# Performance work log

Hardware: AMD Instinct MI355X
Metric: run time of the kernel (lower is better)

Reference implementation:

```python
"""One inference step of a hybrid decoder trunk (DEPTH layers) for two request groups sharing one set of weights.

Each layer: RMSNorm -> ONE combined input projection whose columns are partitioned into
  GLA branch   (q, k, v, SiLU gate path, rank-16 forget-gate code)
  RetNet branch (q, k, v, SiLU gate path)
  two per-channel merge-gate logits (one per branch).
GLA: gated linear attention with data-dependent per-key-channel decay alpha = sigmoid(.)^(1/16).
RetNet: retention with per-head fixed decay gamma_h = 1 - 2^(-5-h) and rotary phase on q/k.
Both run in chunkwise-recurrent form (per-token causal recurrence S_t = diag(a_t) S_{t-1} + k_t v_t^T, o_t = q_t S_t).
Branch outputs: per-head RMSNorm, times SiLU gate, merged by sigmoid gates, ONE output projection, residual add.
Then a per-layer input embedding: h += sigmoid(RMSNorm(h) W_pg) * (p[i] W_pp). Final RMSNorm.

Inputs:
  x_prompt (BATCH, SEQ, D_MODEL), x_sample (DEC_BATCH, DEC_SEQ, D_MODEL)
  state_gla (DEPTH, DEC_BATCH, GLA_HEADS, GLA_DK, GLA_DV)  recurrent GLA state after PAST_LEN tokens
  state_ret (DEPTH, DEC_BATCH, RET_HEADS, RET_DK, RET_DV)  recurrent retention state after PAST_LEN tokens
  p_prompt (DEPTH, BATCH, SEQ, PLE_DIM), p_sample (DEPTH, DEC_BATCH, DEC_SEQ, PLE_DIM)
  weights (stacked over DEPTH) and final norm gain.
Outputs tuple:
  (y_prompt (BATCH, SEQ, D_MODEL),
   y_sample (DEC_BATCH, DEC_SEQ, D_MODEL),
   new_state_gla_prompt (DEPTH, BATCH, GLA_HEADS, GLA_DK, GLA_DV),
   new_state_ret_prompt (DEPTH, BATCH, RET_HEADS, RET_DK, RET_DV),
   new_state_gla_sample (DEPTH, DEC_BATCH, GLA_HEADS, GLA_DK, GLA_DV),
   new_state_ret_sample (DEPTH, DEC_BATCH, RET_HEADS, RET_DK, RET_DV))
"""
import jax, jax.numpy as jnp
from jax import lax
import numpy as np

D_MODEL = 2048
BATCH = 4
SEQ = 2048
DEPTH = 1
DEC_BATCH = 128
DEC_SEQ = 1
PAST_LEN = 16384

PLE_DIM = 256
GLA_HEADS = 4
GLA_DK = D_MODEL // 2 // GLA_HEADS
GLA_DV = D_MODEL // GLA_HEADS
GLA_RANK = 16
GLA_TAU = 16.0
RET_HEADS = 8
RET_DK = D_MODEL // RET_HEADS
RET_DV = D_MODEL // RET_HEADS
ROPE_BASE = 10000.0
CHUNK = 64
EPS = 1e-6

GLA_QK = GLA_HEADS * GLA_DK
GLA_V = GLA_HEADS * GLA_DV
RET_QK = RET_HEADS * RET_DK
RET_V = RET_HEADS * RET_DV
IN_SPLITS = (GLA_QK, GLA_QK, GLA_V, GLA_V, GLA_RANK, RET_QK, RET_QK, RET_V, RET_V, D_MODEL, D_MODEL)
N_IN = GLA_QK * 2 + GLA_V * 2 + GLA_RANK + RET_QK * 2 + RET_V * 2 + D_MODEL * 2


def rmsnorm(x, g=None):
    xf = x.astype(jnp.float32)
    y = xf * lax.rsqrt(jnp.mean(xf * xf, axis=-1, keepdims=True) + EPS)
    if g is not None:
        y = y * g.astype(jnp.float32)
    return y.astype(x.dtype)


def rotary(x, pos):
    half = x.shape[-1] // 2
    inv = 1.0 / (ROPE_BASE ** jnp.linspace(0.0, 1.0, half, dtype=jnp.float32))
    ang = pos[:, None] * inv[None, :]
    cos = jnp.cos(ang)[None, :, None, :]
    sin = jnp.sin(ang)[None, :, None, :]
    xf = x.astype(jnp.float32)
    x1, x2 = xf[..., :half], xf[..., half:]
    return jnp.concatenate([x1 * cos - x2 * sin, x1 * sin + x2 * cos], axis=-1).astype(x.dtype)


def chunked_linear_recurrence(q, k, v, log_a, state):
    """Per-token recurrence S_t = diag(exp(log_a_t)) S_{t-1} + k_t v_t^T, o_t = q_t^T S_t,
    evaluated block-wise (blocks of CHUNK positions) with a scan over blocks.
    q, k: (B, L, H, dk); v: (B, L, H, dv); log_a: (B, L, H, dk) or (B, L, H, 1) (scalar per head);
    state: (B, H, dk, dv). Returns o (B, L, H, dv) and the final state."""
    B, L, H, dk = q.shape
    dv = v.shape[-1]
    da = log_a.shape[-1]
    c = min(CHUNK, L)
    n = -(-L // c)
    pad = n * c - L

    def blocks(t):
        t = jnp.pad(t.astype(jnp.float32), ((0, 0), (0, pad), (0, 0), (0, 0)))
        return t.reshape(B, n, c, H, t.shape[-1]).transpose(1, 0, 3, 2, 4)

    qs, ks, vs, als = blocks(q), blocks(k), blocks(v), blocks(log_a)
    causal = jnp.tril(jnp.ones((c, c), dtype=bool))

    def step(S, blk):
        qc, kc, vc, ac = blk
        b = jnp.cumsum(ac, axis=2)
        diff = jnp.where(causal[:, :, None], b[:, :, :, None, :] - b[:, :, None, :, :], -jnp.inf)
        decay = jnp.exp(diff)
        if da == 1:
            A = jnp.einsum('bhtk,bhsk->bhts', qc, kc) * decay[..., 0]
        else:
            A = jnp.einsum('bhtk,bhsk,bhtsk->bhts', qc, kc, decay)
        o = (jnp.einsum('bhtk,bhkv->bhtv', qc * jnp.exp(b), S)
             + jnp.einsum('bhts,bhsv->bhtv', A, vc))
        b_last = b[:, :, -1:, :]
        S = (jnp.exp(b_last[:, :, 0, :, None]) * S
             + jnp.einsum('bhsk,bhsv->bhkv', kc * jnp.exp(b_last - b), vc))
        return S, o

    S, o = lax.scan(step, state.astype(jnp.float32), (qs, ks, vs, als))
    o = o.transpose(1, 0, 3, 2, 4).reshape(B, n * c, H, dv)[:, :L]
    return o.astype(v.dtype), S.astype(state.dtype)


def hybrid_layer(x, p, pos, st_gla, st_ret, norm_mix, w_in, w_gla_up, b_gla, gla_norm,
                 w_out, norm_ple, w_ple_gate, w_ple_proj):
    B, L, _ = x.shape
    u = rmsnorm(x, norm_mix)
    z = u @ w_in
    offs = np.cumsum(IN_SPLITS)[:-1].tolist()
    q_a, k_a, v_a, g_a, r_a, q_b, k_b, v_b, g_b, m_a, m_b = jnp.split(z, offs, axis=-1)

    q_a = q_a.reshape(B, L, GLA_HEADS, GLA_DK) * (GLA_DK ** -0.5)
    k_a = k_a.reshape(B, L, GLA_HEADS, GLA_DK)
    v_a = v_a.reshape(B, L, GLA_HEADS, GLA_DV)
    log_alpha = jax.nn.log_sigmoid((r_a @ w_gla_up + b_gla).astype(jnp.float32)) / GLA_TAU
    log_alpha = log_alpha.reshape(B, L, GLA_HEADS, GLA_DK)
    o_a, new_gla = chunked_linear_recurrence(q_a, k_a, v_a, log_alpha, st_gla)
    o_a = rmsnorm(o_a, gla_norm).reshape(B, L, GLA_V) * jax.nn.silu(g_a)

    q_b = rotary(q_b.reshape(B, L, RET_HEADS, RET_DK), pos)
    k_b = rotary(k_b.reshape(B, L, RET_HEADS, RET_DK), pos) * (RET_DK ** -0.5)
    v_b = v_b.reshape(B, L, RET_HEADS, RET_DV)
    log_gamma = jnp.log(1.0 - jnp.exp2(-5.0 - jnp.arange(RET_HEADS, dtype=jnp.float32)))
    log_g = jnp.broadcast_to(log_gamma[None, None, :, None], (B, L, RET_HEADS, 1))
    o_b, new_ret = chunked_linear_recurrence(q_b, k_b, v_b, log_g, st_ret)
    o_b = rmsnorm(o_b).reshape(B, L, RET_V) * jax.nn.silu(g_b)

    merged = jax.nn.sigmoid(m_a) * o_a + jax.nn.sigmoid(m_b) * o_b
    h = x + merged @ w_out

    gate = jax.nn.sigmoid(rmsnorm(h, norm_ple) @ w_ple_gate)
    h = h + gate * (p @ w_ple_proj)
    return h, new_gla, new_ret


def setup_inputs(seed: int = 0) -> dict:
    key = jax.random.key(seed)
    ks = jax.random.split(key, 16)

    def nrm(k, shape, s):
        return jax.random.normal(k, shape, jnp.float32) * s

    return {
        'x_prompt': nrm(ks[0], (BATCH, SEQ, D_MODEL), 1.0),
        'x_sample': nrm(ks[1], (DEC_BATCH, DEC_SEQ, D_MODEL), 1.0),
        'state_gla': nrm(ks[2], (DEPTH, DEC_BATCH, GLA_HEADS, GLA_DK, GLA_DV), 0.5),
        'state_ret': nrm(ks[3], (DEPTH, DEC_BATCH, RET_HEADS, RET_DK, RET_DV), 0.5),
        'p_prompt': nrm(ks[4], (DEPTH, BATCH, SEQ, PLE_DIM), 1.0),
        'p_sample': nrm(ks[5], (DEPTH, DEC_BATCH, DEC_SEQ, PLE_DIM), 1.0),
        'norm_mix': 1.0 + nrm(ks[6], (DEPTH, D_MODEL), 0.02),
        'w_in': nrm(ks[7], (DEPTH, D_MODEL, N_IN), D_MODEL ** -0.5),
        'w_gla_up': nrm(ks[8], (DEPTH, GLA_RANK, GLA_QK), GLA_RANK ** -0.5),
        'b_gla': nrm(ks[9], (DEPTH, GLA_QK), 0.1),
        'gla_norm': 1.0 + nrm(ks[10], (DEPTH, GLA_DV), 0.02),
        'w_out': nrm(ks[11], (DEPTH, D_MODEL, D_MODEL), D_MODEL ** -0.5),
        'norm_ple': 1.0 + nrm(ks[12], (DEPTH, D_MODEL), 0.02),
        'w_ple_gate': nrm(ks[13], (DEPTH, D_MODEL, D_MODEL), D_MODEL ** -0.5),
        'w_ple_proj': nrm(ks[14], (DEPTH, PLE_DIM, D_MODEL), PLE_DIM ** -0.5),
        'norm_final': 1.0 + nrm(ks[15], (D_MODEL,), 0.02),
    }


def reference(x_prompt, x_sample, state_gla, state_ret, p_prompt, p_sample, norm_mix, w_in,
              w_gla_up, b_gla, gla_norm, w_out, norm_ple, w_ple_gate, w_ple_proj, norm_final):
    Bp, Lp, _ = x_prompt.shape
    Bs, Ls, _ = x_sample.shape
    pos_prompt = jnp.arange(Lp, dtype=jnp.float32)
    pos_sample = PAST_LEN + jnp.arange(Ls, dtype=jnp.float32)
    hp, hs = x_prompt, x_sample
    gla_p, ret_p, gla_s, ret_s = [], [], [], []
    for i in range(DEPTH):
        lw = (norm_mix[i], w_in[i], w_gla_up[i], b_gla[i], gla_norm[i], w_out[i],
              norm_ple[i], w_ple_gate[i], w_ple_proj[i])
        z_gla = jnp.zeros((Bp, GLA_HEADS, GLA_DK, GLA_DV), x_prompt.dtype)
        z_ret = jnp.zeros((Bp, RET_HEADS, RET_DK, RET_DV), x_prompt.dtype)
        hp, sg, sr = hybrid_layer(hp, p_prompt[i], pos_prompt, z_gla, z_ret, *lw)
        gla_p.append(sg)
        ret_p.append(sr)
        hs, sg, sr = hybrid_layer(hs, p_sample[i], pos_sample, state_gla[i], state_ret[i], *lw)
        gla_s.append(sg)
        ret_s.append(sr)
    y_prompt = rmsnorm(hp, norm_final)
    y_sample = rmsnorm(hs, norm_final)
    return (y_prompt, y_sample, jnp.stack(gla_p), jnp.stack(ret_p), jnp.stack(gla_s), jnp.stack(ret_s))
```

## Files before the change

kernel.hip:

```cpp
#include <hip/hip_runtime.h>
#include <cstdio>
#include <cstdint>
namespace pg8 {
#define PG8_LAS __attribute__((address_space(3)))
typedef unsigned short bf16_t;
typedef short bf16x8 __attribute__((ext_vector_type(8)));
typedef float f32x4 __attribute__((ext_vector_type(4)));
typedef unsigned u32x4 __attribute__((ext_vector_type(4)));
constexpr int BM = 256, BK = 64, HALF = 128, HTB = HALF * BK * 2  , STAGE_BYTES = 8 * HTB, NXCD = 8, WGM = 8;

__host__ __device__ __forceinline__ int lds_byte(int r, int c) { const int st = (r >> 4) * 2 + (c >> 5), rr = r & 15, cc = c & 31, ob = rr * 64 + cc * 2; return st * 1024 + (ob ^ (((ob >> 9) & 1) << 5)); }
__host__ __device__ __forceinline__ void stage_rc(int b, int& R, int& C) { const int st = b / 1024, sb = b % 1024, swz = sb ^ (((sb >> 9) & 1) << 5); R = (st >> 1) * 16 + swz / 64; C = (st & 1) * 32 + (swz % 64) / 2; }
__host__ __device__ __forceinline__ int perm32(int rho) { const int n = rho >> 4, i = rho & 15; return 8 * (i >> 2) + 4 * n + (i & 3); }

struct Unit { int pm, pn; };
struct Gemm { const bf16_t* A; const bf16_t* Bt; int M, N, K; };

struct StaticOrder {
    int nM, nN, nwg, G, c;
    __host__ __device__ void init(int M, int N, int G_, int c_) { nM = M / BM; nN = N / BM; nwg = nM * nN; G = G_; c = c_; }
    __host__ __device__ bool next(int i, Unit& u) const {
        const long L = (long)i * G + c; if (L >= nwg) return false;
        int wgid = (int)L; { const int q = nwg / NXCD, r = nwg % NXCD, xcd = wgid % NXCD, off = wgid / NXCD; wgid = (xcd < r ? xcd * (q + 1) : r * (q + 1) + (xcd - r) * q) + off; }
        const int nig = WGM * nN, gid = wgid / nig, fm = gid * WGM, gsz = (nM - fm) < WGM ? (nM - fm) : WGM;
        u.pm = fm + ((wgid % nig) % gsz); u.pn = (wgid % nig) / gsz; return true;
    }
    __device__ __forceinline__ void a_ready(const Unit&) const {}
    __device__ __forceinline__ void done(const Unit&) const {}
};
__device__ __forceinline__ unsigned cvt_pk_bf16(float lo, float hi) { unsigned r; asm volatile("v_cvt_pk_bf16_f32 %0, %1, %2" : "=v"(r) : "v"(lo), "v"(hi)); return r; }
template <class Epi, class Sched, bool ALIGN_EPI = false, bool SP2 = false>
__device__ __forceinline__ void gemm_phase(PG8_LAS unsigned char* lds, const Gemm g, const Sched& S, const Epi& E) {
    const int tid = threadIdx.x, wid = __builtin_amdgcn_readfirstlane(tid >> 6), lane = tid & 63, wr = wid >> 2, wc = wid & 3, fr = lane & 15, fq = lane >> 4;
    const int K = g.K, nt = K / BK;
    unsigned voffA[2], voffB[2];
#pragma unroll
    for (int i = 0; i < 2; ++i) { int R, C; stage_rc(tid * 16 + i * 8192, R, C); const int Rb = Epi::PERM ? ((R & ~31) + perm32(R & 31)) : R;
        voffA[i] = (unsigned)(R * K + C) * 2u; voffB[i] = (unsigned)(Rb * K + C) * 2u; }
    const size_t kstep = (size_t)(BK * 2);
    const size_t hstep = (size_t)HALF * K * 2;
    const size_t tstep = 2 * hstep;
    const unsigned ldsw = (unsigned)wid * 1024u;
    const int aoff = lds_byte(wr * 64 + fr, fq * 8), boff = lds_byte(wc * 32 + fr, fq * 8);
#define PG8_SA(b, h) (((b) * 2 + (h)) * HTB)
#define PG8_SB(b, h) ((4 + (b) * 2 + (h)) * HTB)
#define PG8_STAGE(bufoff, gbase, voff) do { _Pragma("unroll") for (int _i = 0; _i < 2; ++_i) \
        __builtin_amdgcn_global_load_lds((const unsigned*)((const char*)(gbase) + (voff)[_i]), (PG8_LAS unsigned*)(lds + (bufoff) + ldsw + _i * 8192), 16, 0, 0); } while (0)
#define PG8_LDA(dst, b, h) do { _Pragma("unroll") for (int m = 0; m < 4; ++m) _Pragma("unroll") for (int k = 0; k < 2; ++k) dst[m][k] = *(const PG8_LAS bf16x8*)(lds + PG8_SA(b, h) + aoff + m * 2048 + k * 1024); } while (0)
#define PG8_LDB(dst, b, h) do { _Pragma("unroll") for (int n = 0; n < 2; ++n) _Pragma("unroll") for (int k = 0; k < 2; ++k) dst[n][k] = *(const PG8_LAS bf16x8*)(lds + PG8_SB(b, h) + boff + n * 2048 + k * 1024); } while (0)
#define PG8_MMA(ai, bj, At, Bt) do { __builtin_amdgcn_s_setprio(1); _Pragma("unroll") for (int m = 0; m < 4; ++m) _Pragma("unroll") for (int n = 0; n < 2; ++n) _Pragma("unroll") for (int k = 0; k < 2; ++k) \
        acc[ai][bj][m][n] = __builtin_amdgcn_mfma_f32_16x16x32_bf16(Bt[n][k], At[m][k], acc[ai][bj][m][n], 0, 0, 0); __builtin_amdgcn_s_setprio(0); } while (0)
#define PG8_WAIT_V(n) asm volatile("s_waitcnt vmcnt(" #n ")" ::: "memory")
#define PG8_WAIT_L(n) asm volatile("s_waitcnt lgkmcnt(" #n ")" ::: "memory")
#define PG8_BAR __builtin_amdgcn_s_barrier()
#define PG8_SCHED __builtin_amdgcn_sched_barrier(0)
    Unit cur, nxt; int ui = 0;
    if (!S.next(0, cur)) return;
    f32x4 acc[2][2][4][2];
#pragma unroll
    for (int a = 0; a < 2; ++a)
#pragma unroll
        for (int b = 0; b < 2; ++b)
#pragma unroll
            for (int m = 0; m < 4; ++m)
#pragma unroll
                for (int n = 0; n < 2; ++n) acc[a][b][m][n] = (f32x4){0.f, 0.f, 0.f, 0.f};
    bf16x8 At[4][2], B0[2][2], B1[2][2];
    const char* cA = (const char*)g.A + (size_t)cur.pm * tstep; const char* cB = (const char*)g.Bt + (size_t)cur.pn * tstep;
    S.a_ready(cur);
    if constexpr (SP2) {
        PG8_STAGE(PG8_SB(0, 0), cB, voffB); PG8_STAGE(PG8_SB(0, 1), cB + hstep, voffB); PG8_STAGE(PG8_SA(0, 0), cA, voffA); PG8_STAGE(PG8_SA(0, 1), cA + hstep, voffA);
        if (wr == 1) PG8_BAR;
        PG8_WAIT_V(2); PG8_BAR;
        PG8_STAGE(PG8_SB(1, 0), cB + kstep, voffB); PG8_STAGE(PG8_SA(1, 0), cA + kstep, voffA); PG8_STAGE(PG8_SB(1, 1), cB + hstep + kstep, voffB);
        PG8_WAIT_V(6); PG8_BAR;
    } else {
        PG8_STAGE(PG8_SB(0, 0), cB, voffB); PG8_STAGE(PG8_SA(0, 0), cA, voffA); PG8_STAGE(PG8_SB(0, 1), cB + hstep, voffB); PG8_STAGE(PG8_SA(0, 1), cA + hstep, voffA);
        if (wr == 1) PG8_BAR;
        PG8_WAIT_V(4); PG8_BAR;
        PG8_STAGE(PG8_SB(1, 0), cB + kstep, voffB); PG8_STAGE(PG8_SA(1, 0), cA + kstep, voffA); PG8_STAGE(PG8_SB(1, 1), cB + hstep + kstep, voffB);
        PG8_WAIT_V(6); PG8_BAR;
    }
    for (;;) {
        const bool has_next = S.next(ui + 1, nxt);
        const char* nA = has_next ? (const char*)g.A + (size_t)nxt.pm * tstep : cA; const char* nB = has_next ? (const char*)g.Bt + (size_t)nxt.pn * tstep : cB;
        for (int t = 0; t < nt; t += 2) {
            const bool last = (t == nt - 2);
            const char* a1 = cA + (size_t)(t + 1) * kstep;
            const char* a2 = last ? nA : cA + (size_t)(t + 2) * kstep; const char* b2 = last ? nB : cB + (size_t)(t + 2) * kstep;
            const char* a3 = a2 + kstep; const char* b3 = b2 + kstep;
            if (last && has_next) S.a_ready(nxt);
            if constexpr (SP2) {
            PG8_LDB(B0, 0, 0); PG8_LDB(B1, 0, 1); PG8_SCHED; PG8_LDA(At, 0, 0); PG8_STAGE(PG8_SA(1, 1), a1 + hstep, voffA);
            PG8_WAIT_V(8); PG8_WAIT_L(0); PG8_BAR; PG8_MMA(0, 0, At, B0); PG8_MMA(0, 1, At, B1); PG8_BAR; PG8_SCHED;
            PG8_LDA(At, 0, 1); PG8_STAGE(PG8_SB(0, 0), b2, voffB); PG8_STAGE(PG8_SB(0, 1), b2 + hstep, voffB); PG8_STAGE(PG8_SA(0, 0), a2, voffA);
            PG8_WAIT_V(8); PG8_WAIT_L(0); PG8_BAR; PG8_MMA(1, 0, At, B0); PG8_MMA(1, 1, At, B1); PG8_BAR; PG8_SCHED;
            PG8_LDB(B0, 1, 0); PG8_LDB(B1, 1, 1); PG8_SCHED; PG8_LDA(At, 1, 0); PG8_STAGE(PG8_SA(0, 1), a2 + hstep, voffA);
            PG8_WAIT_V(8); PG8_WAIT_L(0); PG8_BAR; PG8_MMA(0, 0, At, B0); PG8_MMA(0, 1, At, B1); PG8_BAR; PG8_SCHED;
            PG8_LDA(At, 1, 1); PG8_STAGE(PG8_SB(1, 0), b3, voffB); PG8_STAGE(PG8_SB(1, 1), b3 + hstep, voffB); PG8_STAGE(PG8_SA(1, 0), a3, voffA);
            PG8_WAIT_V(8); PG8_WAIT_L(0); PG8_BAR; PG8_MMA(1, 0, At, B0); PG8_MMA(1, 1, At, B1); PG8_BAR; PG8_SCHED;
            } else {
            PG8_LDB(B0, 0, 0); PG8_SCHED; PG8_LDA(At, 0, 0); PG8_STAGE(PG8_SA(1, 1), a1 + hstep, voffA);
            PG8_WAIT_L(8); PG8_BAR; PG8_WAIT_L(0); PG8_MMA(0, 0, At, B0); PG8_BAR; PG8_SCHED;
            PG8_LDB(B1, 0, 1); PG8_STAGE(PG8_SB(0, 0), b2, voffB);
            PG8_BAR; PG8_WAIT_L(0); PG8_MMA(0, 1, At, B1); PG8_BAR;
            PG8_LDA(At, 0, 1); PG8_STAGE(PG8_SA(0, 0), a2, voffA);
            PG8_BAR; PG8_WAIT_L(0); PG8_MMA(1, 0, At, B0); PG8_BAR; PG8_SCHED;
            PG8_STAGE(PG8_SB(0, 1), b2 + hstep, voffB);
            PG8_WAIT_V(6); PG8_BAR; PG8_MMA(1, 1, At, B1); PG8_BAR;
            PG8_LDB(B0, 1, 0); PG8_SCHED; PG8_LDA(At, 1, 0); PG8_STAGE(PG8_SA(0, 1), a2 + hstep, voffA);
            PG8_WAIT_L(8); PG8_BAR; PG8_WAIT_L(0); PG8_MMA(0, 0, At, B0); PG8_BAR; PG8_SCHED;
            PG8_LDB(B1, 1, 1); PG8_STAGE(PG8_SB(1, 0), b3, voffB);
            PG8_BAR; PG8_WAIT_L(0); PG8_MMA(0, 1, At, B1); PG8_BAR;
            PG8_LDA(At, 1, 1); PG8_STAGE(PG8_SA(1, 0), a3, voffA);
            PG8_BAR; PG8_WAIT_L(0); PG8_MMA(1, 0, At, B0); PG8_BAR; PG8_SCHED;
            PG8_STAGE(PG8_SB(1, 1), b3 + hstep, voffB);
            PG8_WAIT_V(6); PG8_BAR; PG8_MMA(1, 1, At, B1); PG8_BAR;
            }
        }
        if constexpr (ALIGN_EPI) { if (wr == 0) PG8_BAR; }
        if constexpr (!Epi::AFTER_DRAIN) { E(acc, cur, wr, wc, fr, fq); S.done(cur); }
        if (!has_next) break;
#pragma unroll
        for (int a = 0; a < 2; ++a)
#pragma unroll
            for (int b = 0; b < 2; ++b)
#pragma unroll
                for (int m = 0; m < 4; ++m)
#pragma unroll
                    for (int n = 0; n < 2; ++n) acc[a][b][m][n] = (f32x4){0.f, 0.f, 0.f, 0.f};
        cur = nxt; cA = nA; cB = nB; ++ui;
        if constexpr (ALIGN_EPI) { if (wr == 1) PG8_BAR; }
    }
    PG8_WAIT_V(0);
    if constexpr (!ALIGN_EPI) { if (wr == 0) PG8_BAR; }
    PG8_BAR;
    if constexpr (Epi::AFTER_DRAIN) { E.fused(acc, cur, wr, wc, fr, fq, lds, wid, lane); S.done(cur); }
#undef PG8_SA
#undef PG8_SB
#undef PG8_STAGE
#undef PG8_LDA
#undef PG8_LDB
#undef PG8_MMA
#undef PG8_WAIT_V
#undef PG8_WAIT_L
#undef PG8_BAR
#undef PG8_SCHED
}
}
namespace pg8 {
struct EpiZ {
    static constexpr bool PERM = true, AFTER_DRAIN = false;
    bf16_t* O; int ldc;
    __device__ __forceinline__ void operator()(const f32x4 (&acc)[2][2][4][2], const Unit& u, int wr, int wc, int fr, int fq) const {
        const int row0 = u.pm * BM + wr * 64 + fr, col0 = u.pn * BM + wc * 32 + 8 * fq;
#pragma unroll
        for (int ai = 0; ai < 2; ++ai)
#pragma unroll
            for (int m = 0; m < 4; ++m) { bf16_t* rowp = O + (size_t)(row0 + ai * HALF + m * 16) * ldc + col0;
#pragma unroll
                for (int bj = 0; bj < 2; ++bj) { const f32x4 v0 = acc[ai][bj][m][0], v1 = acc[ai][bj][m][1];
                    u32x4 w; w.x = cvt_pk_bf16(v0[0], v0[1]); w.y = cvt_pk_bf16(v0[2], v0[3]); w.z = cvt_pk_bf16(v1[0], v1[1]); w.w = cvt_pk_bf16(v1[2], v1[3]);
                    *(u32x4*)(rowp + bj * HALF) = w; } }
    }
};
struct EpiResid {
    static constexpr bool PERM = false, AFTER_DRAIN = false;
    const float* xp; const float* xs; float* H;
    __device__ __forceinline__ void operator()(const f32x4 (&acc)[2][2][4][2], const Unit& u, int wr, int wc, int fr, int fq) const {
        const int row0 = u.pm * BM + wr * 64 + fr, col0 = u.pn * BM + wc * 32 + 4 * fq;
#pragma unroll
        for (int ai = 0; ai < 2; ++ai)
#pragma unroll
            for (int m = 0; m < 4; ++m) { const int r = row0 + ai * HALF + m * 16;
                const float* xr = r < 8192 ? xp + (size_t)r * 2048 : xs + (size_t)(r - 8192) * 2048; const bool real = r < 8320;
                float* hp = H + (size_t)r * 2048 + col0;
#pragma unroll
                for (int bj = 0; bj < 2; ++bj)
#pragma unroll
                    for (int n = 0; n < 2; ++n) { f32x4 xv = (f32x4){0.f, 0.f, 0.f, 0.f}; if (real) xv = *(const f32x4*)(xr + col0 + bj * HALF + n * 16);
                        *(f32x4*)(hp + bj * HALF + n * 16) = acc[ai][bj][m][n] + xv; } }
    }
};
struct EpiF32 {
    static constexpr bool PERM = false, AFTER_DRAIN = false;
    float* C;
    __device__ __forceinline__ void operator()(const f32x4 (&acc)[2][2][4][2], const Unit& u, int wr, int wc, int fr, int fq) const {
        const int row0 = u.pm * BM + wr * 64 + fr, col0 = u.pn * BM + wc * 32 + 4 * fq;
#pragma unroll
        for (int ai = 0; ai < 2; ++ai)
#pragma unroll
            for (int m = 0; m < 4; ++m) { float* cp = C + (size_t)(row0 + ai * HALF + m * 16) * 2048 + col0;
#pragma unroll
                for (int bj = 0; bj < 2; ++bj)
#pragma unroll
                    for (int n = 0; n < 2; ++n) *(f32x4*)(cp + bj * HALF + n * 16) = acc[ai][bj][m][n]; }
    }
};
struct EpiGate {
    static constexpr bool PERM = false, AFTER_DRAIN = false;
    const float* H; const float* PP; float* out;
    __device__ __forceinline__ void operator()(const f32x4 (&acc)[2][2][4][2], const Unit& u, int wr, int wc, int fr, int fq) const {
        const int row0 = u.pm * BM + wr * 64 + fr, col0 = u.pn * BM + wc * 32 + 4 * fq;
#pragma unroll
        for (int ai = 0; ai < 2; ++ai)
#pragma unroll
            for (int m = 0; m < 4; ++m) { const int r = row0 + ai * HALF + m * 16; if (r < 8320) { const size_t off = (size_t)r * 2048 + col0;
#pragma unroll
                for (int bj = 0; bj < 2; ++bj)
#pragma unroll
                    for (int n = 0; n < 2; ++n) { const f32x4 hv = *(const f32x4*)(H + off + bj * HALF + n * 16), pv = *(const f32x4*)(PP + off + bj * HALF + n * 16), a = acc[ai][bj][m][n]; f32x4 o;
#pragma unroll
                        for (int e = 0; e < 4; ++e) o[e] = hv[e] + pv[e] / (1.f + __expf(-a[e]));
                        *(f32x4*)(out + off + bj * HALF + n * 16) = o; } } }
    }
};
}
constexpr int NWAVES = 8;
#ifndef MK_N_LAUNCHES
#define MK_N_LAUNCHES 1
#endif
constexpr int N_LAUNCHES = MK_N_LAUNCHES;
constexpr int PER_PHASE = 9;
constexpr int DM = 2048, MP = 8192, MS = 128, MR = 8320, MPAD = 8448, SEQ = 2048;
constexpr int NIN = 18448, NZ = 18432, PLE = 256;
constexpr int ZQA = 0, ZKA = 1024, ZVA = 2048, ZGA = 4096, ZQB = 6144, ZKB = 8192, ZVB = 10240, ZGB = 12288, ZMA = 14336, ZMB = 16384;
constexpr int SRC_RA = 6144;
constexpr float EPS = 1e-6f;
constexpr size_t MiB = 1u << 20;
constexpr size_t WS_CTL = 0, CTL_ZERO_BYTES = 64 * 1024;
constexpr size_t WS_WIN = 1 * MiB;
constexpr size_t WS_WOUT = 73 * MiB;
constexpr size_t WS_WGATE = 81 * MiB;
constexpr size_t WS_WPP = 89 * MiB;
constexpr size_t WS_U = 90 * MiB;
constexpr size_t WS_PB = 123 * MiB;
constexpr size_t WS_RA = 128 * MiB;
constexpr size_t WS_ROPE = 129 * MiB;
constexpr size_t WS_DLAST = 132 * MiB;
constexpr size_t WS_Z = 133 * MiB;
constexpr size_t WS_OA = 430 * MiB;
constexpr size_t WS_OB = 496 * MiB;
constexpr size_t WS_MERGED = 562 * MiB;
constexpr size_t WS_H = 595 * MiB;
constexpr size_t WS_PP = 661 * MiB;
constexpr size_t WS_HN = 727 * MiB;
constexpr size_t WS_END = 760 * MiB;
static_assert(WS_Z + (size_t)MPAD * NZ * 2 <= WS_OA && WS_WIN + (size_t)NZ * DM * 2 <= WS_WOUT, "ws map");
constexpr size_t OUT_Y = 0, OUT_GLA_P = (size_t)MR * DM, OUT_RET_P = OUT_GLA_P + 2097152, OUT_GLA_S = OUT_RET_P + 2097152, OUT_RET_S = OUT_GLA_S + 67108864, OUT_END = OUT_RET_S + 67108864;
constexpr int CW_BAR = 4096;
constexpr int RING_OFF = 0, RING_BYTES = 131072;
constexpr int LDS_BYTES = 160 * 1024;
constexpr int MISC_OFF = LDS_BYTES - 256;
#define GAS __attribute__((address_space(1)))
#define LAS __attribute__((address_space(3)))
typedef unsigned short bf16;
typedef unsigned v4u __attribute__((ext_vector_type(4)));
typedef unsigned v2u __attribute__((ext_vector_type(2)));
typedef float f32x4 __attribute__((ext_vector_type(4)));
typedef short bf16x8 __attribute__((ext_vector_type(8)));
typedef GAS unsigned gu32;
#define LDS_WAIT() asm volatile("s_waitcnt lgkmcnt(0)" ::: "memory")
__device__ __forceinline__ unsigned f2bf(float f) { unsigned u = __builtin_bit_cast(unsigned, f); return (u + 0x7fffu + ((u >> 16) & 1u)) >> 16; }
__device__ __forceinline__ unsigned pk2(float lo, float hi) { return f2bf(lo) | (f2bf(hi) << 16); }
__device__ __forceinline__ float bf2f(unsigned b) { return __builtin_bit_cast(float, b << 16); }
__device__ __forceinline__ float bflo(unsigned w) { return __builtin_bit_cast(float, w << 16); }
__device__ __forceinline__ float bfhi(unsigned w) { return __builtin_bit_cast(float, w & 0xffff0000u); }
__device__ __forceinline__ float sigm(float x) { return 1.f / (1.f + __expf(-x)); }
__device__ __forceinline__ float log_sigmoid(float x) { return fminf(x, 0.f) - log1pf(expf(-fabsf(x))); }
__device__ __forceinline__ float wave_sum(float v) {
#pragma unroll
    for (int o = 1; o < 64; o <<= 1) v += __shfl_xor(v, o);
    return v;
}
#define XB_SPIN_CAP_OVERRIDE 1
#define XB_TMO      128
#define XB_XCNT(j)  (256  + 64 * (j))
#define XB_XSUB(j)  (1280 + 64 * (j))
#define XB_XGEN(j)  (2304 + 64 * (j))
#define XB_TOP      3328
#define XB_TOPGEN   3392
#define XCD_BAR_WORDS 3456
#define XB_SPIN_CAP (1u << 23)

__device__ __forceinline__ unsigned xb_ld(unsigned* p)              { return __hip_atomic_load(p, __ATOMIC_RELAXED, __HIP_MEMORY_SCOPE_AGENT); }
__device__ __forceinline__ unsigned xb_add(unsigned* p, unsigned v) { return __hip_atomic_fetch_add(p, v, __ATOMIC_RELAXED, __HIP_MEMORY_SCOPE_AGENT); }
__device__ __forceinline__ unsigned xb_xcc_id() { return (unsigned)__builtin_amdgcn_s_getreg((3 << 11) | 20) & 0xFu; }
#define XB_SPIN(cond, bar) do { unsigned _sp = 0; while (cond) { __builtin_amdgcn_s_sleep(1); \
    if ((++_sp & 255u) == 0u) { if (xb_ld(&(bar)[XB_TMO])) break; if (_sp > XB_SPIN_CAP) { atomicAdd(&(bar)[XB_TMO], 1u); break; } } } } while (0)

struct XcdBarrier {
    unsigned* bar; unsigned x;
    volatile LAS unsigned* st;
};

__device__ __forceinline__ XcdBarrier xcd_barrier_post(unsigned* bar, volatile LAS unsigned* st) {
    XcdBarrier b; b.bar = bar; b.x = xb_xcc_id(); b.st = st;
    if (threadIdx.x == 0) (void)xb_add(&bar[XB_XCNT(b.x)], 1u);
    return b;
}
__device__ __forceinline__ void xcd_barrier_complete(unsigned* bar, unsigned x, unsigned& nloc, unsigned& nx) {
    const unsigned G = gridDim.x * gridDim.y * gridDim.z;
    unsigned sum, cnt, mine, sp = 0u;
    for (;;) {
        sum = 0u; cnt = 0u; mine = 0u;
#pragma unroll
        for (unsigned j = 0; j < 16; ++j) { const unsigned c = xb_ld(&bar[XB_XCNT(j)]); sum += c; cnt += (c > 0u) ? 1u : 0u; mine = (j == x) ? c : mine; }
        if (sum == G) break;
        __builtin_amdgcn_s_sleep(1);
        if ((++sp & 255u) == 0u) { if (xb_ld(&bar[XB_TMO])) break; if (sp > XB_SPIN_CAP) { atomicAdd(&bar[XB_TMO], 1u); break; } }
    }
    nloc = mine > 0u ? mine : 1u; nx = cnt > 0u ? cnt : 1u;
}

__device__ __forceinline__ void xcd_barrier(const XcdBarrier& b) {
    asm volatile("s_waitcnt vmcnt(0)" ::: "memory");
    __syncthreads();
    if (threadIdx.x == 0) {
        unsigned* bar = b.bar;
        __builtin_amdgcn_s_waitcnt(0);
        unsigned nloc = b.st[0], nx = b.st[1];
        if (nloc == 0u) { xcd_barrier_complete(bar, b.x, nloc, nx); b.st[0] = nloc; b.st[1] = nx; }
        const unsigned old = xb_add(&bar[XB_XSUB(b.x)], 1u);
        const unsigned gen = old / nloc;
        if (old + 1u == (gen + 1u) * nloc) {
            __builtin_amdgcn_fence(__ATOMIC_RELEASE, "agent");
            asm volatile("s_waitcnt vmcnt(0)" ::: "memory");
            const unsigned og = xb_add(&bar[XB_TOP], 1u);
            const unsigned tg = og / nx;
            if (og + 1u == (tg + 1u) * nx) xb_add(&bar[XB_TOPGEN], 1u);
            else XB_SPIN(xb_ld(&bar[XB_TOPGEN]) == tg, bar);
            __builtin_amdgcn_fence(__ATOMIC_ACQUIRE, "agent");
            xb_add(&bar[XB_XGEN(b.x)], 1u);
            asm volatile("s_waitcnt vmcnt(0)" ::: "memory");
        } else {
            XB_SPIN(xb_ld(&bar[XB_XGEN(b.x)]) == gen, bar);
            __builtin_amdgcn_fence(__ATOMIC_ACQUIRE, "agent");
            asm volatile("s_waitcnt vmcnt(0)" ::: "memory");
        }
    }
    __syncthreads();
}
struct Args { const float* in[16]; float* out; unsigned char* ws; int ph_lo, ph_hi, li, pad; };
enum { I_XP = 0, I_XS, I_SGLA, I_SRET, I_PP, I_PS, I_NMIX, I_WIN, I_WUP, I_BGLA, I_GNORM, I_WOUT, I_NPLE, I_WGATE, I_WPP, I_NFIN };

__device__ __forceinline__ void p0_transpose_item(const float* W, int K, int Nsrc, int nblk, bf16* WT, LAS float* scr, int item, int lane, int gap_at) {
    const int kb = item / nblk, nb = item % nblk, k0 = 64 * kb, n0 = 32 * nb, ns = n0 + (n0 >= gap_at ? 16 : 0);
#pragma unroll 8
    for (int i = 0; i < 32; ++i) { const int kk = 2 * i + (lane >> 5); scr[kk * 33 + (lane & 31)] = W[(size_t)(k0 + kk) * Nsrc + ns + (lane & 31)]; }
    LDS_WAIT(); asm volatile("" ::: "memory");
    const int c = lane & 7;
#pragma unroll
    for (int j = 0; j < 4; ++j) { const int n = (lane >> 3) + 8 * j; const LAS float* s = scr + (8 * c) * 33 + n;
        v4u o; o.x = pk2(s[0 * 33], s[1 * 33]); o.y = pk2(s[2 * 33], s[3 * 33]); o.z = pk2(s[4 * 33], s[5 * 33]); o.w = pk2(s[6 * 33], s[7 * 33]);
        *(GAS v4u*)(WT + (size_t)(n0 + n) * K + k0 + 8 * c) = o; }
    LDS_WAIT(); asm volatile("" ::: "memory");
}
__device__ __forceinline__ const float* xrow_ptr(const Args& a, int r) { return r < MP ? a.in[I_XP] + (size_t)r * DM : a.in[I_XS] + (size_t)(r - MP) * DM; }

__device__ __forceinline__ void p0_prologue(const Args& a, LAS unsigned char* lds, int gw, int NGW, int wave, int lane) {
    unsigned char* ws = a.ws;
    LAS float* scr = (LAS float*)(lds + RING_OFF + wave * 16384);
    constexpr int I_IN = (DM / 64) * (NZ / 32), I_O = (DM / 64) * (DM / 32), I_G = I_O, I_P = (PLE / 64) * (DM / 32);
    constexpr int NITEMS = I_IN + I_O + I_G + I_P;
    for (int it = gw; it < NITEMS; it += NGW) {
        int r = it;
        if (r < I_IN) { p0_transpose_item(a.in[I_WIN], DM, NIN, NZ / 32, (bf16*)(ws + WS_WIN), scr, r, lane, SRC_RA); continue; } r -= I_IN;
        if (r < I_O) { p0_transpose_item(a.in[I_WOUT], DM, DM, DM / 32, (bf16*)(ws + WS_WOUT), scr, r, lane, 1 << 30); continue; } r -= I_O;
        if (r < I_G) { p0_transpose_item(a.in[I_WGATE], DM, DM, DM / 32, (bf16*)(ws + WS_WGATE), scr, r, lane, 1 << 30); continue; } r -= I_G;
        p0_transpose_item(a.in[I_WPP], PLE, DM, DM / 32, (bf16*)(ws + WS_WPP), scr, r, lane, 1 << 30);
    }
    {
        const float* g = a.in[I_NMIX]; const float* wr = a.in[I_WIN] + SRC_RA; bf16* U = (bf16*)(ws + WS_U); float* RA = (float*)(ws + WS_RA);
        for (int rp = gw; rp < MR / 2; rp += NGW) {
            const int r0 = 2 * rp;
            const f32x4* x0 = (const f32x4*)xrow_ptr(a, r0) + lane; const f32x4* x1 = (const f32x4*)xrow_ptr(a, r0 + 1) + lane;
            f32x4 v0[8], v1[8]; float s0 = 0.f, s1 = 0.f;
#pragma unroll
            for (int j = 0; j < 8; ++j) { v0[j] = x0[64 * j]; v1[j] = x1[64 * j];
                s0 += (v0[j].x * v0[j].x + v0[j].y * v0[j].y) + (v0[j].z * v0[j].z + v0[j].w * v0[j].w);
                s1 += (v1[j].x * v1[j].x + v1[j].y * v1[j].y) + (v1[j].z * v1[j].z + v1[j].w * v1[j].w); }
            const float rs0 = rsqrtf(wave_sum(s0) * (1.f / DM) + EPS), rs1 = rsqrtf(wave_sum(s1) * (1.f / DM) + EPS);
            float acc0[16], acc1[16];
#pragma unroll
            for (int q = 0; q < 16; ++q) { acc0[q] = 0.f; acc1[q] = 0.f; }
            unsigned long long* o0 = (unsigned long long*)(U + (size_t)r0 * DM) + lane; unsigned long long* o1 = (unsigned long long*)(U + (size_t)(r0 + 1) * DM) + lane;
#pragma unroll
            for (int j = 0; j < 8; ++j) {
                const f32x4 gv = *((const f32x4*)g + lane + 64 * j);
                f32x4 u0 = v0[j] * rs0 * gv, u1 = v1[j] * rs1 * gv;
                o0[64 * j] = (unsigned long long)pk2(u0.x, u0.y) | ((unsigned long long)pk2(u0.z, u0.w) << 32);
                o1[64 * j] = (unsigned long long)pk2(u1.x, u1.y) | ((unsigned long long)pk2(u1.z, u1.w) << 32);
#pragma unroll
                for (int e = 0; e < 4; ++e) { const int k = 256 * j + 4 * lane + e; const f32x4* wp = (const f32x4*)(wr + (size_t)k * NIN);
#pragma unroll
                    for (int q4 = 0; q4 < 4; ++q4) { const f32x4 w = wp[q4];
#pragma unroll
                        for (int t = 0; t < 4; ++t) { acc0[q4 * 4 + t] += u0[e] * w[t]; acc1[q4 * 4 + t] += u1[e] * w[t]; } } }
            }
#pragma unroll
            for (int q = 0; q < 16; ++q) { acc0[q] = wave_sum(acc0[q]); acc1[q] = wave_sum(acc1[q]); }
            if (lane < 16) { float s = 0.f, t = 0.f;
#pragma unroll
                for (int q = 0; q < 16; ++q) { s = (lane == q) ? acc0[q] : s; t = (lane == q) ? acc1[q] : t; }
                RA[(size_t)r0 * 16 + lane] = s; RA[(size_t)(r0 + 1) * 16 + lane] = t; }
        }
    }
    {
        bf16* PB = (bf16*)(ws + WS_PB); const int tid = gw * 64 + lane, NT = NGW * 64;
        for (int i = tid; i < MR * (PLE / 4); i += NT) { const int r = i / (PLE / 4), c4 = i % (PLE / 4);
            const float* src = r < MP ? a.in[I_PP] + (size_t)r * PLE : a.in[I_PS] + (size_t)(r - MP) * PLE;
            const f32x4 v = *((const f32x4*)src + c4);
            *((unsigned long long*)(PB + (size_t)r * PLE) + c4) = (unsigned long long)pk2(v.x, v.y) | ((unsigned long long)pk2(v.z, v.w) << 32); }
        float* RT = (float*)(ws + WS_ROPE);
        for (int i = tid; i < 2049 * 128; i += NT) { const int pr = i >> 7, ii = i & 127; const float pos = pr == 2048 ? 16384.f : (float)pr;
            const float e = (float)ii / 127.0f; const float inv = 1.0f / powf(10000.0f, e); const float ang = pos * inv;
            const double rev = (double)ang * 0.15915494309189533577; const float fr = (float)(rev - __builtin_rint(rev));
            RT[2 * i] = __builtin_amdgcn_cosf(fr); RT[2 * i + 1] = __builtin_amdgcn_sinf(fr); }
    }
}

__device__ __forceinline__ void p2_gate(const Args& a, int vcu, int G, int tid) {
    unsigned char* ws = a.ws; bf16* Z = (bf16*)(ws + WS_Z); const float* RA = (const float*)(ws + WS_RA); float* DL = (float*)(ws + WS_DLAST);
    const float* wup = a.in[I_WUP]; const float* bg = a.in[I_BGLA];
    for (int it = vcu; it < 256; it += G) {
        const int g = it >> 1, c = (it & 1) * 512 + tid;
        float w[16];
#pragma unroll
        for (int j = 0; j < 16; ++j) w[j] = wup[j * 1024 + c];
        const float bias = bg[c]; float bc = 0.f;
        for (int t = 0; t < 64; ++t) { const int row = g * 64 + t; const float* ra = RA + (size_t)row * 16; float x = bias;
#pragma unroll
            for (int j = 0; j < 16; ++j) x += ra[j] * w[j];
            bc += log_sigmoid(x) * (1.f / 16.f);
            bf16* zq = Z + (size_t)row * NZ + ZQA + c; bf16* zk = Z + (size_t)row * NZ + ZKA + c;
            const float q = bf2f(*zq), k = bf2f(*zk);
            *zq = (bf16)f2bf(q * 0.0625f * expf(bc)); *zk = (bf16)f2bf(k * expf(-bc)); }
        DL[(size_t)g * 1024 + c] = expf(bc);
    }
    const float* RT = (const float*)(ws + WS_ROPE);
    for (int r = vcu; r < MP; r += G) {
        const int pos = r & (SEQ - 1), t1 = (r & 63) + 1;
#pragma unroll
        for (int pp = 0; pp < 2; ++pp) { const int p = tid + 512 * pp, h = p >> 7, i = p & 127;
            const float lg = logf(1.0f - exp2f(-5.0f - (float)h)); const float dq = expf(lg * (float)t1), dk = expf(-lg * (float)t1) * 0.0625f;
            const float cs = RT[2 * (pos * 128 + i)], sn = RT[2 * (pos * 128 + i) + 1];
            bf16* q1 = Z + (size_t)r * NZ + ZQB + h * 256 + i; bf16* k1 = Z + (size_t)r * NZ + ZKB + h * 256 + i;
            const float qa = bf2f(q1[0]), qb = bf2f(q1[128]), ka = bf2f(k1[0]), kb = bf2f(k1[128]);
            q1[0] = (bf16)f2bf((qa * cs - qb * sn) * dq); q1[128] = (bf16)f2bf((qa * sn + qb * cs) * dq);
            k1[0] = (bf16)f2bf((ka * cs - kb * sn) * dk); k1[128] = (bf16)f2bf((ka * sn + kb * cs) * dk); }
    }
}

constexpr int QS_STR = 528, KT_STR = 144;
constexpr int R_QS = 0, R_KS = 33792, R_KT = 67584, R_VT = 104448, R_AS = 113664, R_ST = 122880, R_END = 156672;
static_assert(R_END <= MISC_OFF, "recurrence LDS map");
__device__ __forceinline__ bf16x8 ldfrag(const LAS unsigned char* p) { return *(const LAS bf16x8*)p; }
__device__ __forceinline__ void p3_recurrence(const Args& a, LAS unsigned char* lds, int vcu, int G, int tid, int wave, int lane) {
    unsigned char* ws = a.ws; const bf16* Z = (const bf16*)(ws + WS_Z); const float* DL = (const float*)(ws + WS_DLAST);
    const int fr = lane & 15, fq = lane >> 4;
    for (int item = vcu; item < 256; item += G) {
        const bool gla = item < 128; const int it = gla ? item : item - 128;
        const int b = it >> 5, h = gla ? (it >> 3) & 3 : (it >> 2) & 7, ds = gla ? it & 7 : it & 3;
        const int dv = gla ? 512 : 256, nh = gla ? 4 : 8;
        const int cq = (gla ? ZQA : ZQB) + h * 256, ck = (gla ? ZKA : ZKB) + h * 256, cv = (gla ? ZVA : ZVB) + h * dv + ds * 64;
        float* O = (float*)(ws + (gla ? WS_OA : WS_OB)); const int ocol = h * dv + ds * 64;
        const float lgam = logf(1.0f - exp2f(-5.0f - (float)h)); const float dret = expf(64.f * lgam);
        f32x4 sacc[2][4];
#pragma unroll
        for (int ci = 0; ci < 2; ++ci)
#pragma unroll
            for (int di = 0; di < 4; ++di) sacc[ci][di] = (f32x4){0.f, 0.f, 0.f, 0.f};
        for (int i = tid; i < 33792 / 16; i += 512) *(LAS v4u*)(lds + R_ST + i * 16) = (v4u){0u, 0u, 0u, 0u};
        for (int n = 0; n < 32; ++n) {
            const int r0 = b * SEQ + n * 64;
#pragma unroll
            for (int i = 0; i < 4; ++i) { const int p = tid + 512 * i, row = p >> 5, pc = p & 31;
                const v4u vq = *(const v4u*)(Z + (size_t)(r0 + row) * NZ + cq + pc * 8), vk = *(const v4u*)(Z + (size_t)(r0 + row) * NZ + ck + pc * 8);
                *(LAS v4u*)(lds + R_QS + row * QS_STR + pc * 16) = vq; *(LAS v4u*)(lds + R_KS + row * QS_STR + pc * 16) = vk; }
#pragma unroll
            for (int i = 0; i < 4; ++i) { const int p = tid + 512 * i, s = p & 63, pc = p >> 6;
                const v4u vk = *(const v4u*)(Z + (size_t)(r0 + s) * NZ + ck + pc * 8);
                LAS unsigned short* kt = (LAS unsigned short*)(lds + R_KT + (pc * 8) * KT_STR + s * 2);
                kt[0 * (KT_STR / 2)] = (unsigned short)vk.x; kt[1 * (KT_STR / 2)] = (unsigned short)(vk.x >> 16); kt[2 * (KT_STR / 2)] = (unsigned short)vk.y; kt[3 * (KT_STR / 2)] = (unsigned short)(vk.y >> 16);
                kt[4 * (KT_STR / 2)] = (unsigned short)vk.z; kt[5 * (KT_STR / 2)] = (unsigned short)(vk.z >> 16); kt[6 * (KT_STR / 2)] = (unsigned short)vk.w; kt[7 * (KT_STR / 2)] = (unsigned short)(vk.w >> 16); }
            { const int s = tid & 63, pc = tid >> 6;
                const v4u vv = *(const v4u*)(Z + (size_t)(r0 + s) * NZ + cv + pc * 8);
                LAS unsigned short* vt = (LAS unsigned short*)(lds + R_VT + (pc * 8) * KT_STR + s * 2);
                vt[0 * (KT_STR / 2)] = (unsigned short)vv.x; vt[1 * (KT_STR / 2)] = (unsigned short)(vv.x >> 16); vt[2 * (KT_STR / 2)] = (unsigned short)vv.y; vt[3 * (KT_STR / 2)] = (unsigned short)(vv.y >> 16);
                vt[4 * (KT_STR / 2)] = (unsigned short)vv.z; vt[5 * (KT_STR / 2)] = (unsigned short)(vv.z >> 16); vt[6 * (KT_STR / 2)] = (unsigned short)vv.w; vt[7 * (KT_STR / 2)] = (unsigned short)(vv.w >> 16); }
            __syncthreads();
            { const int ti = wave >> 1;
#pragma unroll
                for (int sj = 0; sj < 2; ++sj) { const int si = 2 * (wave & 1) + sj; f32x4 acc = (f32x4){0.f, 0.f, 0.f, 0.f};
#pragma unroll
                    for (int kk = 0; kk < 8; ++kk) { const bf16x8 af = ldfrag(lds + R_QS + (ti * 16 + fr) * QS_STR + (kk * 32 + fq * 8) * 2), bfm = ldfrag(lds + R_KS + (si * 16 + fr) * QS_STR + (kk * 32 + fq * 8) * 2);
                        acc = __builtin_amdgcn_mfma_f32_16x16x32_bf16(af, bfm, acc, 0, 0, 0); }
                    const int s = si * 16 + fr;
#pragma unroll
                    for (int e = 0; e < 4; ++e) { const int t = ti * 16 + fq * 4 + e; const float v = (s <= t) ? acc[e] : 0.f;
                        *(LAS unsigned short*)(lds + R_AS + t * KT_STR + s * 2) = (unsigned short)f2bf(v); } } }
            __syncthreads();
            { const int ti = wave >> 1;
#pragma unroll
                for (int dj = 0; dj < 2; ++dj) { const int di = 2 * (wave & 1) + dj; f32x4 acc = (f32x4){0.f, 0.f, 0.f, 0.f};
#pragma unroll
                    for (int kk = 0; kk < 8; ++kk) { const bf16x8 af = ldfrag(lds + R_QS + (ti * 16 + fr) * QS_STR + (kk * 32 + fq * 8) * 2), bfm = ldfrag(lds + R_ST + (di * 16 + fr) * QS_STR + (kk * 32 + fq * 8) * 2);
                        acc = __builtin_amdgcn_mfma_f32_16x16x32_bf16(af, bfm, acc, 0, 0, 0); }
#pragma unroll
                    for (int kk = 0; kk < 2; ++kk) { const bf16x8 af = ldfrag(lds + R_AS + (ti * 16 + fr) * KT_STR + (kk * 32 + fq * 8) * 2), bfm = ldfrag(lds + R_VT + (di * 16 + fr) * KT_STR + (kk * 32 + fq * 8) * 2);
                        acc = __builtin_amdgcn_mfma_f32_16x16x32_bf16(af, bfm, acc, 0, 0, 0); }
#pragma unroll
                    for (int e = 0; e < 4; ++e) O[(size_t)(r0 + ti * 16 + fq * 4 + e) * DM + ocol + di * 16 + fr] = acc[e]; } }
#pragma unroll
            for (int ci = 0; ci < 2; ++ci) { const int ct = 2 * wave + ci;
#pragma unroll
                for (int kk = 0; kk < 2; ++kk) { const bf16x8 af = ldfrag(lds + R_KT + (ct * 16 + fr) * KT_STR + (kk * 32 + fq * 8) * 2);
#pragma unroll
                    for (int di = 0; di < 4; ++di) { const bf16x8 bfm = ldfrag(lds + R_VT + (di * 16 + fr) * KT_STR + (kk * 32 + fq * 8) * 2);
                        sacc[ci][di] = __builtin_amdgcn_mfma_f32_16x16x32_bf16(af, bfm, sacc[ci][di], 0, 0, 0); } } }
            __syncthreads();
#pragma unroll
            for (int ci = 0; ci < 2; ++ci) { const int c0 = (2 * wave + ci) * 16 + fq * 4; f32x4 dl;
                if (gla) dl = *(const f32x4*)(DL + (size_t)(b * 32 + n) * 1024 + h * 256 + c0); else dl = (f32x4){dret, dret, dret, dret};
#pragma unroll
                for (int di = 0; di < 4; ++di) { sacc[ci][di] = sacc[ci][di] * dl; const f32x4 v = sacc[ci][di];
                    v2u w; w.x = pk2(v[0], v[1]); w.y = pk2(v[2], v[3]);
                    *(LAS v2u*)(lds + R_ST + (di * 16 + fr) * QS_STR + c0 * 2) = w; } }
            __syncthreads();
        }
        float* SO = a.out + (gla ? OUT_GLA_P : OUT_RET_P) + (size_t)(b * nh + h) * 256 * dv + ds * 64;
#pragma unroll
        for (int ci = 0; ci < 2; ++ci)
#pragma unroll
            for (int di = 0; di < 4; ++di)
#pragma unroll
                for (int e = 0; e < 4; ++e) SO[(size_t)((2 * wave + ci) * 16 + fq * 4 + e) * dv + di * 16 + fr] = sacc[ci][di][e];
    }
}

__device__ __forceinline__ void p3_decode(const Args& a, LAS unsigned char* lds, int vcu, int G, int tid) {
    unsigned char* ws = a.ws; const bf16* Z = (const bf16*)(ws + WS_Z); const float* RA = (const float*)(ws + WS_RA); const float* RT = (const float*)(ws + WS_ROPE);
    const float* sgla = a.in[I_SGLA]; const float* sret = a.in[I_SRET];
    asm volatile("" : "+s"(sgla), "+s"(sret));
    LAS float* sa = (LAS float*)lds; LAS float* sq = sa + 256; LAS float* sk = sq + 256; LAS float* red = sk + 256;
    for (int item = vcu; item < 1536; item += G) {
        const bool gla = item < 512; const int it = gla ? item : item - 512;
        const int b = gla ? it >> 2 : it >> 3, h = gla ? it & 3 : it & 7, row = MP + b;
        const bf16* zr = Z + (size_t)row * NZ;
        __syncthreads();
        if (gla) { if (tid < 256) { const int c = h * 256 + tid; float x = a.in[I_BGLA][c];
#pragma unroll
                for (int j = 0; j < 16; ++j) x += RA[(size_t)row * 16 + j] * a.in[I_WUP][j * 1024 + c];
                sa[tid] = expf(log_sigmoid(x) * (1.f / 16.f)); sq[tid] = bf2f(zr[ZQA + c]) * 0.0625f; sk[tid] = bf2f(zr[ZKA + c]); } }
        else { if (tid < 128) { const int i = tid; const float cs = RT[2 * (2048 * 128 + i)], sn = RT[2 * (2048 * 128 + i) + 1];
                const float qa = bf2f(zr[ZQB + h * 256 + i]), qb = bf2f(zr[ZQB + h * 256 + 128 + i]), ka = bf2f(zr[ZKB + h * 256 + i]), kb = bf2f(zr[ZKB + h * 256 + 128 + i]);
                sq[i] = qa * cs - qb * sn; sq[i + 128] = qa * sn + qb * cs; sk[i] = (ka * cs - kb * sn) * 0.0625f; sk[i + 128] = (ka * sn + kb * cs) * 0.0625f; } }
        __syncthreads();
        const int dv = gla ? 512 : 256, ngrp = gla ? 4 : 8, rows = gla ? 64 : 32, dg = gla ? (tid & 127) : (tid & 63), cg = gla ? (tid >> 7) : (tid >> 6);
        const float gam = 1.0f - exp2f(-5.0f - (float)h);
        const v2u vraw = *(const v2u*)(zr + (gla ? ZVA + h * 512 : ZVB + h * 256) + 4 * dg);
        const f32x4 v4 = (f32x4){bflo(vraw.x), bfhi(vraw.x), bflo(vraw.y), bfhi(vraw.y)};
        const size_t sbase = (size_t)(b * (gla ? 4 : 8) + h) * 256 * dv + 4 * dg;
        const float* Sin = (gla ? sgla : sret) + sbase; float* Sout = a.out + (gla ? OUT_GLA_S : OUT_RET_S) + sbase;
        f32x4 oacc = (f32x4){0.f, 0.f, 0.f, 0.f};
        for (int c0 = cg * rows; c0 < (cg + 1) * rows; c0 += 8) {
            f32x4 sv[8];
#pragma unroll
            for (int u = 0; u < 8; ++u) sv[u] = *(const f32x4*)(Sin + (size_t)(c0 + u) * dv);
#pragma unroll
            for (int u = 0; u < 8; ++u) { const int c = c0 + u; const float ac = gla ? sa[c] : gam; const f32x4 sn = sv[u] * ac + v4 * sk[c];
                *(f32x4*)(Sout + (size_t)c * dv) = sn; oacc += sn * sq[c]; }
        }
        *(LAS f32x4*)(red + cg * 512 + 4 * dg) = oacc;
        __syncthreads();
        if (tid < dv / 4) { f32x4 s = (f32x4){0.f, 0.f, 0.f, 0.f};
            for (int g = 0; g < ngrp; ++g) s += *(LAS f32x4*)(red + g * 512 + 4 * tid);
            *(f32x4*)((float*)(ws + (gla ? WS_OA : WS_OB)) + (size_t)row * DM + h * dv + 4 * tid) = s; }
    }
    __syncthreads();
}

__device__ __forceinline__ void p4_merge(const Args& a, int gw, int NGW, int lane) {
    unsigned char* ws = a.ws; const bf16* Z = (const bf16*)(ws + WS_Z); const float* OA = (const float*)(ws + WS_OA); const float* OB = (const float*)(ws + WS_OB); bf16* MG = (bf16*)(ws + WS_MERGED);
    const float* gn = a.in[I_GNORM];
    for (int r = gw; r < MR; r += NGW) {
        f32x4 oa[8], ob[8]; float sa2[8], sb2[8];
#pragma unroll
        for (int j = 0; j < 8; ++j) { oa[j] = *(const f32x4*)(OA + (size_t)r * DM + 256 * j + 4 * lane); ob[j] = *(const f32x4*)(OB + (size_t)r * DM + 256 * j + 4 * lane);
            sa2[j] = (oa[j].x * oa[j].x + oa[j].y * oa[j].y) + (oa[j].z * oa[j].z + oa[j].w * oa[j].w); sb2[j] = (ob[j].x * ob[j].x + ob[j].y * ob[j].y) + (ob[j].z * ob[j].z + ob[j].w * ob[j].w); }
        float ra[4], rb[8];
#pragma unroll
        for (int hh = 0; hh < 4; ++hh) ra[hh] = rsqrtf(wave_sum(sa2[2 * hh] + sa2[2 * hh + 1]) * (1.f / 512.f) + EPS);
#pragma unroll
        for (int hb = 0; hb < 8; ++hb) rb[hb] = rsqrtf(wave_sum(sb2[hb]) * (1.f / 256.f) + EPS);
        const bf16* zr = Z + (size_t)r * NZ;
#pragma unroll
        for (int j = 0; j < 8; ++j) { const int col = 256 * j + 4 * lane;
            const v2u ga = *(const v2u*)(zr + ZGA + col), gb = *(const v2u*)(zr + ZGB + col), ma = *(const v2u*)(zr + ZMA + col), mb = *(const v2u*)(zr + ZMB + col);
            const f32x4 gnv = *(const f32x4*)(gn + (col & 511));
            const float gav[4] = {bflo(ga.x), bfhi(ga.x), bflo(ga.y), bfhi(ga.y)}, gbv[4] = {bflo(gb.x), bfhi(gb.x), bflo(gb.y), bfhi(gb.y)};
            const float mav[4] = {bflo(ma.x), bfhi(ma.x), bflo(ma.y), bfhi(ma.y)}, mbv[4] = {bflo(mb.x), bfhi(mb.x), bflo(mb.y), bfhi(mb.y)};
            float o[4];
#pragma unroll
            for (int e = 0; e < 4; ++e) { const float na = oa[j][e] * ra[j >> 1] * gnv[e], nb = ob[j][e] * rb[j];
                o[e] = sigm(mav[e]) * (na * gav[e] * sigm(gav[e])) + sigm(mbv[e]) * (nb * gbv[e] * sigm(gbv[e])); }
            v2u w; w.x = pk2(o[0], o[1]); w.y = pk2(o[2], o[3]);
            *(v2u*)(MG + (size_t)r * DM + col) = w; }
    }
}
__device__ __forceinline__ void p6_norm_bf16(const float* H, const float* g, bf16* HN, int nrows, int gw, int NGW, int lane) {
    for (int r = gw; r < nrows; r += NGW) { const f32x4* x = (const f32x4*)(H + (size_t)r * DM) + lane; f32x4 v[8]; float s = 0.f;
#pragma unroll
        for (int j = 0; j < 8; ++j) { v[j] = x[64 * j]; s += (v[j].x * v[j].x + v[j].y * v[j].y) + (v[j].z * v[j].z + v[j].w * v[j].w); }
        const float rs = rsqrtf(wave_sum(s) * (1.f / DM) + EPS);
        unsigned long long* o = (unsigned long long*)(HN + (size_t)r * DM) + lane;
#pragma unroll
        for (int j = 0; j < 8; ++j) { const f32x4 gv = *((const f32x4*)g + lane + 64 * j); const f32x4 u = v[j] * rs * gv;
            o[64 * j] = (unsigned long long)pk2(u.x, u.y) | ((unsigned long long)pk2(u.z, u.w) << 32); } }
}
__device__ __forceinline__ void p8_norm_inplace(float* Y, const float* g, int nrows, int gw, int NGW, int lane) {
    for (int r = gw; r < nrows; r += NGW) { f32x4* x = (f32x4*)(Y + (size_t)r * DM) + lane; f32x4 v[8]; float s = 0.f;
#pragma unroll
        for (int j = 0; j < 8; ++j) { v[j] = x[64 * j]; s += (v[j].x * v[j].x + v[j].y * v[j].y) + (v[j].z * v[j].z + v[j].w * v[j].w); }
        const float rs = rsqrtf(wave_sum(s) * (1.f / DM) + EPS);
#pragma unroll
        for (int j = 0; j < 8; ++j) { const f32x4 gv = *((const f32x4*)g + lane + 64 * j); x[64 * j] = v[j] * rs * gv; } }
}
__global__ void __launch_bounds__(NWAVES * 64, 2) fwd_kernel(Args args) {
    extern __shared__ __attribute__((aligned(16))) unsigned char lds_raw[];
    LAS unsigned char* lds = (LAS unsigned char*)lds_raw;
    const int tid = threadIdx.x, lane = tid & 63, wave = __builtin_amdgcn_readfirstlane(tid >> 6);
    const int G = gridDim.x, bx = blockIdx.x;
    const int vcu = (G % 8 == 0) ? (bx % 8) * (G / 8) + bx / 8 : bx;
    const int gw = vcu * NWAVES + wave, NGW = G * NWAVES;
    volatile LAS unsigned* MISC = (volatile LAS unsigned*)(lds + MISC_OFF);
    if (tid < 64) MISC[tid] = 0u;
    __syncthreads();
    unsigned char* ws = args.ws;
    XcdBarrier bar; bar.bar = (unsigned*)(ws + WS_CTL) + CW_BAR; bar.x = 0; bar.st = nullptr;
    if (N_LAUNCHES == 1) bar = xcd_barrier_post((unsigned*)(ws + WS_CTL) + CW_BAR, MISC + 8);
    const int lo = args.ph_lo, hi = args.ph_hi;
#define IN(k) (lo <= (k) && (k) < hi)
#define SEAM(k) do { if (N_LAUNCHES == 1 && IN(k) && IN((k) + 1)) xcd_barrier(bar); } while (0)
    if (IN(0)) p0_prologue(args, lds, gw, NGW, wave, lane);
    SEAM(0);
    if (IN(1)) {
        pg8::Gemm g{(const pg8::bf16_t*)(ws + WS_U), (const pg8::bf16_t*)(ws + WS_WIN), MPAD, NZ, DM}; pg8::StaticOrder S; S.init(MPAD, NZ, G, bx);
        pg8::EpiZ E{(pg8::bf16_t*)(ws + WS_Z), NZ};
        pg8::gemm_phase<pg8::EpiZ, pg8::StaticOrder, true, true>(lds + RING_OFF, g, S, E);
    }
    SEAM(1);
    if (IN(2)) p2_gate(args, vcu, G, tid);
    SEAM(2);
    if (IN(3)) { p3_recurrence(args, lds, vcu, G, tid, wave, lane); p3_decode(args, lds, vcu, G, tid); }
    SEAM(3);
    if (IN(4)) p4_merge(args, gw, NGW, lane);
    SEAM(4);
    if (IN(5)) {
        { pg8::Gemm g{(const pg8::bf16_t*)(ws + WS_MERGED), (const pg8::bf16_t*)(ws + WS_WOUT), MPAD, DM, DM}; pg8::StaticOrder S; S.init(MPAD, DM, G, bx);
          pg8::EpiResid E{args.in[I_XP], args.in[I_XS], (float*)(ws + WS_H)};
          pg8::gemm_phase<pg8::EpiResid, pg8::StaticOrder, true, true>(lds + RING_OFF, g, S, E); }
        { pg8::Gemm g{(const pg8::bf16_t*)(ws + WS_PB), (const pg8::bf16_t*)(ws + WS_WPP), MPAD, DM, PLE}; pg8::StaticOrder S; S.init(MPAD, DM, G, bx);
          pg8::EpiF32 E{(float*)(ws + WS_PP)};
          pg8::gemm_phase<pg8::EpiF32, pg8::StaticOrder, true, true>(lds + RING_OFF, g, S, E); }
    }
    SEAM(5);
    if (IN(6)) p6_norm_bf16((const float*)(ws + WS_H), args.in[I_NPLE], (bf16*)(ws + WS_HN), MPAD, gw, NGW, lane);
    SEAM(6);
    if (IN(7)) {
        pg8::Gemm g{(const pg8::bf16_t*)(ws + WS_HN), (const pg8::bf16_t*)(ws + WS_WGATE), MPAD, DM, DM}; pg8::StaticOrder S; S.init(MPAD, DM, G, bx);
        pg8::EpiGate E{(const float*)(ws + WS_H), (const float*)(ws + WS_PP), args.out + OUT_Y};
        pg8::gemm_phase<pg8::EpiGate, pg8::StaticOrder, true, true>(lds + RING_OFF, g, S, E);
    }
    SEAM(7);
    if (IN(8)) p8_norm_inplace(args.out + OUT_Y, args.in[I_NFIN], MR, gw, NGW, lane);
#undef IN
#undef SEAM
}

extern "C" void kernel_launch(void* const* d_in, const int* in_sizes, int n_in, void* d_out, int out_size, void* d_ws, size_t ws_size, hipStream_t stream) {
    static int grid = 0;
    if (grid == 0) {
        if (n_in != 16 || (size_t)out_size != OUT_END || ws_size < WS_END) { fprintf(stderr, "kernel_launch: unexpected shapes: n_in %d out %d ws %zu (need out %zu ws >= %zu); nothing launched\n", n_in, out_size, ws_size, (size_t)OUT_END, (size_t)WS_END); grid = -1; return; }
        int dev = 0, cus = 0, per_cu = 0;
        if (hipGetDevice(&dev) != hipSuccess || hipDeviceGetAttribute(&cus, hipDeviceAttributeMultiprocessorCount, dev) != hipSuccess) { fprintf(stderr, "kernel_launch: device query failed\n"); grid = -1; return; }
        if (hipFuncSetAttribute((const void*)fwd_kernel, hipFuncAttributeMaxDynamicSharedMemorySize, LDS_BYTES) != hipSuccess) { fprintf(stderr, "kernel_launch: hipFuncSetAttribute(%d B LDS) failed\n", LDS_BYTES); grid = -1; return; }
        if (hipOccupancyMaxActiveBlocksPerMultiprocessor(&per_cu, (const void*)fwd_kernel, NWAVES * 64, LDS_BYTES) != hipSuccess || per_cu < 1) { fprintf(stderr, "kernel_launch: occupancy query says %d blocks/CU; nothing launched\n", per_cu); (void)hipGetLastError(); grid = -1; return; }
        grid = cus;
    }
    if (grid < 0) return;
    if (hipMemsetAsync((char*)d_ws + WS_CTL, 0, CTL_ZERO_BYTES, stream) != hipSuccess) { fprintf(stderr, "kernel_launch: memset failed\n"); return; }
    Args a{};
    for (int i = 0; i < 16; ++i) a.in[i] = (const float*)d_in[i];
    a.out = (float*)d_out; a.ws = (unsigned char*)d_ws;
    for (int li = 0; li < N_LAUNCHES; ++li) {
        a.ph_lo = (N_LAUNCHES == PER_PHASE) ? li : 0; a.ph_hi = (N_LAUNCHES == PER_PHASE) ? li + 1 : PER_PHASE; a.li = li;
        hipLaunchKernelGGL(fwd_kernel, dim3(grid), dim3(NWAVES * 64), LDS_BYTES, stream, a);
        const hipError_t le = hipPeekAtLastError();
        if (le != hipSuccess) { fprintf(stderr, "kernel_launch: launch %d failed: %s\n", li, hipGetErrorName(le)); break; }
    }
}
```

Baseline: 1.639 ms.

## Split-K the 128 decode rows in each GEMM and fold gate/rope math into epilogues

Each GEMM is now scheduled as two kinds of work units. The 8192 prompt rows use ordinary 256x256 tiles. The padded decode block of 128 rows is split along K into 8 slabs, each written as fp32 partial sums and reduced later inside the norm phases, so this thin tail is spread over more workgroups instead of being a single-tile straggler. The GLA forget-gate cumulative log-decay and the RetNet rotary/decay scaling move into a precomputed table plus the input-projection epilogue, replacing a separate gate pass. The cost is extra workspace, slab write and reduction traffic, and more complex epilogues; it also adds unused probe and repeat knobs.

```diff
diff --git a/kernel.hip b/kernel.hip
--- a/kernel.hip
+++ b/kernel.hip
@@ -13,7 +13,7 @@
 __host__ __device__ __forceinline__ void stage_rc(int b, int& R, int& C) { const int st = b / 1024, sb = b % 1024, swz = sb ^ (((sb >> 9) & 1) << 5); R = (st >> 1) * 16 + swz / 64; C = (st & 1) * 32 + (swz % 64) / 2; }
 __host__ __device__ __forceinline__ int perm32(int rho) { const int n = rho >> 4, i = rho & 15; return 8 * (i >> 2) + 4 * n + (i & 3); }
 
-struct Unit { int pm, pn; };
+struct Unit { int pm, pn, k0, nt, kind; };
 struct Gemm { const bf16_t* A; const bf16_t* Bt; int M, N, K; };
 
 struct StaticOrder {
@@ -23,16 +23,30 @@
         const long L = (long)i * G + c; if (L >= nwg) return false;
         int wgid = (int)L; { const int q = nwg / NXCD, r = nwg % NXCD, xcd = wgid % NXCD, off = wgid / NXCD; wgid = (xcd < r ? xcd * (q + 1) : r * (q + 1) + (xcd - r) * q) + off; }
         const int nig = WGM * nN, gid = wgid / nig, fm = gid * WGM, gsz = (nM - fm) < WGM ? (nM - fm) : WGM;
-        u.pm = fm + ((wgid % nig) % gsz); u.pn = (wgid % nig) / gsz; return true;
+        u.pm = fm + ((wgid % nig) % gsz); u.pn = (wgid % nig) / gsz; u.k0 = 0; u.nt = 0; u.kind = 0; return true;
     }
     __device__ __forceinline__ void a_ready(const Unit&) const {}
     __device__ __forceinline__ void done(const Unit&) const {}
 };
+struct SplitOrder {
+    int nM, nN, nwg, G, c, npre, nsplit, ntk, prekind;
+    __host__ __device__ void init(int nM_, int nN_, int ntk_, int nsplit_, int prekind_, int G_, int c_) { nM = nM_; nN = nN_; nwg = nM * nN; G = G_; c = c_; nsplit = nsplit_; npre = nN_ * nsplit_; ntk = ntk_; prekind = prekind_; }
+    __host__ __device__ bool next(int i, Unit& u) const {
+        const long L = (long)i * G + c; if (L >= npre + nwg) return false;
+        if (L < npre) { const int s = (int)L; u.pm = nM; u.pn = s % nN; const int ks = s / nN; u.nt = ntk / nsplit; u.k0 = ks * u.nt; u.kind = prekind; return true; }
+        int wgid = (int)(L - npre); { const int q = nwg / NXCD, r = nwg % NXCD, xcd = wgid % NXCD, off = wgid / NXCD; wgid = (xcd < r ? xcd * (q + 1) : r * (q + 1) + (xcd - r) * q) + off; }
+        const int nig = WGM * nN, gid = wgid / nig, fm = gid * WGM, gsz = (nM - fm) < WGM ? (nM - fm) : WGM;
+        u.pm = fm + ((wgid % nig) % gsz); u.pn = (wgid % nig) / gsz; u.k0 = 0; u.nt = ntk; u.kind = 0; return true;
+    }
+    __device__ __forceinline__ void a_ready(const Unit&) const {}
+    __device__ __forceinline__ void done(const Unit&) const {}
+};
+
 __device__ __forceinline__ unsigned cvt_pk_bf16(float lo, float hi) { unsigned r; asm volatile("v_cvt_pk_bf16_f32 %0, %1, %2" : "=v"(r) : "v"(lo), "v"(hi)); return r; }
 template <class Epi, class Sched, bool ALIGN_EPI = false, bool SP2 = false>
 __device__ __forceinline__ void gemm_phase(PG8_LAS unsigned char* lds, const Gemm g, const Sched& S, const Epi& E) {
     const int tid = threadIdx.x, wid = __builtin_amdgcn_readfirstlane(tid >> 6), lane = tid & 63, wr = wid >> 2, wc = wid & 3, fr = lane & 15, fq = lane >> 4;
-    const int K = g.K, nt = K / BK;
+    const int K = g.K;
     unsigned voffA[2], voffB[2];
 #pragma unroll
     for (int i = 0; i < 2; ++i) { int R, C; stage_rc(tid * 16 + i * 8192, R, C); const int Rb = Epi::PERM ? ((R & ~31) + perm32(R & 31)) : R;
@@ -66,7 +80,7 @@
 #pragma unroll
                 for (int n = 0; n < 2; ++n) acc[a][b][m][n] = (f32x4){0.f, 0.f, 0.f, 0.f};
     bf16x8 At[4][2], B0[2][2], B1[2][2];
-    const char* cA = (const char*)g.A + (size_t)cur.pm * tstep; const char* cB = (const char*)g.Bt + (size_t)cur.pn * tstep;
+    const char* cA = (const char*)g.A + (size_t)cur.pm * tstep + (size_t)cur.k0 * kstep; const char* cB = (const char*)g.Bt + (size_t)cur.pn * tstep + (size_t)cur.k0 * kstep;
     S.a_ready(cur);
     if constexpr (SP2) {
         PG8_STAGE(PG8_SB(0, 0), cB, voffB); PG8_STAGE(PG8_SB(0, 1), cB + hstep, voffB); PG8_STAGE(PG8_SA(0, 0), cA, voffA); PG8_STAGE(PG8_SA(0, 1), cA + hstep, voffA);
@@ -83,7 +97,8 @@
     }
     for (;;) {
         const bool has_next = S.next(ui + 1, nxt);
-        const char* nA = has_next ? (const char*)g.A + (size_t)nxt.pm * tstep : cA; const char* nB = has_next ? (const char*)g.Bt + (size_t)nxt.pn * tstep : cB;
+        const char* nA = has_next ? (const char*)g.A + (size_t)nxt.pm * tstep + (size_t)nxt.k0 * kstep : cA; const char* nB = has_next ? (const char*)g.Bt + (size_t)nxt.pn * tstep + (size_t)nxt.k0 * kstep : cB;
+        const int nt = cur.nt;
         for (int t = 0; t < nt; t += 2) {
             const bool last = (t == nt - 2);
             const char* a1 = cA + (size_t)(t + 1) * kstep;
@@ -151,9 +166,46 @@
 namespace pg8 {
 struct EpiZ {
     static constexpr bool PERM = true, AFTER_DRAIN = false;
-    bf16_t* O; int ldc;
+    bf16_t* O; int ldc; float* slab; const float* EB; const float* COS; const float* SIN;
     __device__ __forceinline__ void operator()(const f32x4 (&acc)[2][2][4][2], const Unit& u, int wr, int wc, int fr, int fq) const {
         const int row0 = u.pm * BM + wr * 64 + fr, col0 = u.pn * BM + wc * 32 + 8 * fq;
+        if (u.kind == 1) { const int ks = u.k0 / u.nt;
+#pragma unroll
+            for (int m = 0; m < 4; ++m) { float* sp = slab + (size_t)(ks * 128 + wr * 64 + m * 16 + fr) * ldc + col0;
+#pragma unroll
+                for (int bj = 0; bj < 2; ++bj) { *(f32x4*)(sp + bj * HALF) = acc[0][bj][m][0]; *(f32x4*)(sp + bj * HALF + 4) = acc[0][bj][m][1]; } }
+            return; }
+        const int pn = u.pn;
+        if (pn < 8) {
+            const bool isq = pn < 4; const int ch0 = col0 - (isq ? 0 : 1024);
+#pragma unroll
+            for (int ai = 0; ai < 2; ++ai)
+#pragma unroll
+                for (int m = 0; m < 4; ++m) { const int r = row0 + ai * HALF + m * 16; bf16_t* rowp = O + (size_t)r * ldc + col0; const float* ebp = EB + (size_t)r * 1024 + ch0;
+#pragma unroll
+                    for (int bj = 0; bj < 2; ++bj) { const f32x4 b0 = *(const f32x4*)(ebp + bj * HALF), b1 = *(const f32x4*)(ebp + bj * HALF + 4); f32x4 v0 = acc[ai][bj][m][0], v1 = acc[ai][bj][m][1];
+#pragma unroll
+                        for (int e = 0; e < 4; ++e) { v0[e] *= isq ? 0.0625f * __expf(b0[e]) : __expf(-b0[e]); v1[e] *= isq ? 0.0625f * __expf(b1[e]) : __expf(-b1[e]); }
+                        u32x4 w; w.x = cvt_pk_bf16(v0[0], v0[1]); w.y = cvt_pk_bf16(v0[2], v0[3]); w.z = cvt_pk_bf16(v1[0], v1[1]); w.w = cvt_pk_bf16(v1[2], v1[3]);
+                        *(u32x4*)(rowp + bj * HALF) = w; } }
+            return; }
+        if (pn >= 24 && pn < 40) {
+            const bool isq = pn < 32; const int h = isq ? pn - 24 : pn - 32; const int i0 = wc * 32 + 8 * fq;
+            const float lg = __logf(1.0f - exp2f(-5.0f - (float)h));
+#pragma unroll
+            for (int ai = 0; ai < 2; ++ai)
+#pragma unroll
+                for (int m = 0; m < 4; ++m) { const int r = row0 + ai * HALF + m * 16; bf16_t* rowp = O + (size_t)r * ldc + col0; const int pos = r & 2047; const float t1 = (float)((r & 63) + 1);
+                    const float sc = isq ? __expf(lg * t1) : 0.0625f * __expf(-lg * t1);
+                    const float* cp = COS + pos * 128 + i0; const float* sp = SIN + pos * 128 + i0;
+                    const f32x4 c0 = *(const f32x4*)cp, c1 = *(const f32x4*)(cp + 4), s0 = *(const f32x4*)sp, s1 = *(const f32x4*)(sp + 4);
+                    const f32x4 a0 = acc[ai][0][m][0], a1 = acc[ai][0][m][1], b0 = acc[ai][1][m][0], b1 = acc[ai][1][m][1];
+                    const f32x4 y00 = (a0 * c0 - b0 * s0) * sc, y01 = (a1 * c1 - b1 * s1) * sc, y10 = (a0 * s0 + b0 * c0) * sc, y11 = (a1 * s1 + b1 * c1) * sc;
+                    u32x4 w; w.x = cvt_pk_bf16(y00[0], y00[1]); w.y = cvt_pk_bf16(y00[2], y00[3]); w.z = cvt_pk_bf16(y01[0], y01[1]); w.w = cvt_pk_bf16(y01[2], y01[3]);
+                    *(u32x4*)rowp = w;
+                    w.x = cvt_pk_bf16(y10[0], y10[1]); w.y = cvt_pk_bf16(y10[2], y10[3]); w.z = cvt_pk_bf16(y11[0], y11[1]); w.w = cvt_pk_bf16(y11[2], y11[3]);
+                    *(u32x4*)(rowp + HALF) = w; }
+            return; }
 #pragma unroll
         for (int ai = 0; ai < 2; ++ai)
 #pragma unroll
@@ -166,9 +218,17 @@
 };
 struct EpiResid {
     static constexpr bool PERM = false, AFTER_DRAIN = false;
-    const float* xp; const float* xs; float* H;
+    const float* xp; const float* xs; float* H; float* slab;
     __device__ __forceinline__ void operator()(const f32x4 (&acc)[2][2][4][2], const Unit& u, int wr, int wc, int fr, int fq) const {
         const int row0 = u.pm * BM + wr * 64 + fr, col0 = u.pn * BM + wc * 32 + 4 * fq;
+        if (u.kind == 1) { const int ks = u.k0 / u.nt;
+#pragma unroll
+            for (int m = 0; m < 4; ++m) { float* sp = slab + (size_t)(ks * 128 + wr * 64 + m * 16 + fr) * 2048 + col0;
+#pragma unroll
+                for (int bj = 0; bj < 2; ++bj)
+#pragma unroll
+                    for (int n = 0; n < 2; ++n) *(f32x4*)(sp + bj * HALF + n * 16) = acc[0][bj][m][n]; }
+            return; }
 #pragma unroll
         for (int ai = 0; ai < 2; ++ai)
 #pragma unroll
@@ -199,9 +259,17 @@
 };
 struct EpiGate {
     static constexpr bool PERM = false, AFTER_DRAIN = false;
-    const float* H; const float* PP; float* out;
+    const float* H; const float* PP; float* out; float* slab;
     __device__ __forceinline__ void operator()(const f32x4 (&acc)[2][2][4][2], const Unit& u, int wr, int wc, int fr, int fq) const {
         const int row0 = u.pm * BM + wr * 64 + fr, col0 = u.pn * BM + wc * 32 + 4 * fq;
+        if (u.kind == 1) { const int ks = u.k0 / u.nt;
+#pragma unroll
+            for (int m = 0; m < 4; ++m) { float* sp = slab + (size_t)(ks * 128 + wr * 64 + m * 16 + fr) * 2048 + col0;
+#pragma unroll
+                for (int bj = 0; bj < 2; ++bj)
+#pragma unroll
+                    for (int n = 0; n < 2; ++n) *(f32x4*)(sp + bj * HALF + n * 16) = acc[0][bj][m][n]; }
+            return; }
 #pragma unroll
         for (int ai = 0; ai < 2; ++ai)
 #pragma unroll
@@ -222,6 +290,8 @@
 #endif
 constexpr int N_LAUNCHES = MK_N_LAUNCHES;
 constexpr int PER_PHASE = 9;
+constexpr int PROBE_PHASE = -1;
+constexpr int REP0 = 1, REP1 = 1, REP3A = 1, REP3B = 1, REP4 = 1, REP5 = 1, REP6 = 1, REP7 = 1;
 constexpr int DM = 2048, MP = 8192, MS = 128, MR = 8320, MPAD = 8448, SEQ = 2048;
 constexpr int NIN = 18448, NZ = 18432, PLE = 256;
 constexpr int ZQA = 0, ZKA = 1024, ZVA = 2048, ZGA = 4096, ZQB = 6144, ZKB = 8192, ZVB = 10240, ZGB = 12288, ZMA = 14336, ZMB = 16384;
@@ -236,7 +306,8 @@
 constexpr size_t WS_U = 90 * MiB;
 constexpr size_t WS_PB = 123 * MiB;
 constexpr size_t WS_RA = 128 * MiB;
-constexpr size_t WS_ROPE = 129 * MiB;
+constexpr size_t WS_COS = 129 * MiB;
+constexpr size_t WS_SIN = 130 * MiB + 65536;
 constexpr size_t WS_DLAST = 132 * MiB;
 constexpr size_t WS_Z = 133 * MiB;
 constexpr size_t WS_OA = 430 * MiB;
@@ -245,7 +316,11 @@
 constexpr size_t WS_H = 595 * MiB;
 constexpr size_t WS_PP = 661 * MiB;
 constexpr size_t WS_HN = 727 * MiB;
-constexpr size_t WS_END = 760 * MiB;
+constexpr size_t WS_ZSLAB = 760 * MiB;
+constexpr size_t WS_SLAB2 = 832 * MiB;
+constexpr size_t WS_EB = 840 * MiB;
+constexpr size_t WS_END = 872 * MiB;
+constexpr int NSPLIT = 8;
 static_assert(WS_Z + (size_t)MPAD * NZ * 2 <= WS_OA && WS_WIN + (size_t)NZ * DM * 2 <= WS_WOUT, "ws map");
 constexpr size_t OUT_Y = 0, OUT_GLA_P = (size_t)MR * DM, OUT_RET_P = OUT_GLA_P + 2097152, OUT_GLA_S = OUT_RET_P + 2097152, OUT_RET_S = OUT_GLA_S + 67108864, OUT_END = OUT_RET_S + 67108864;
 constexpr int CW_BAR = 4096;
@@ -358,8 +433,74 @@
 }
 __device__ __forceinline__ const float* xrow_ptr(const Args& a, int r) { return r < MP ? a.in[I_XP] + (size_t)r * DM : a.in[I_XS] + (size_t)(r - MP) * DM; }
 
-__device__ __forceinline__ void p0_prologue(const Args& a, LAS unsigned char* lds, int gw, int NGW, int wave, int lane) {
+__device__ __forceinline__ void p0_rows(const Args& a, int gw, int NGW, int lane) {
     unsigned char* ws = a.ws;
+    {
+        const float* g = a.in[I_NMIX]; const float* wr = a.in[I_WIN] + SRC_RA; bf16* U = (bf16*)(ws + WS_U); float* RA = (float*)(ws + WS_RA);
+        for (int rp = gw; rp < MR / 2; rp += NGW) {
+            const int r0 = 2 * rp;
+            const f32x4* x0 = (const f32x4*)xrow_ptr(a, r0) + lane; const f32x4* x1 = (const f32x4*)xrow_ptr(a, r0 + 1) + lane;
+            f32x4 v0[8], v1[8]; float s0 = 0.f, s1 = 0.f;
+#pragma unroll
+            for (int j = 0; j < 8; ++j) { v0[j] = x0[64 * j]; v1[j] = x1[64 * j];
+                s0 += (v0[j].x * v0[j].x + v0[j].y * v0[j].y) + (v0[j].z * v0[j].z + v0[j].w * v0[j].w);
+                s1 += (v1[j].x * v1[j].x + v1[j].y * v1[j].y) + (v1[j].z * v1[j].z + v1[j].w * v1[j].w); }
+            const float rs0 = rsqrtf(wave_sum(s0) * (1.f / DM) + EPS), rs1 = rsqrtf(wave_sum(s1) * (1.f / DM) + EPS);
+            float acc0[16], acc1[16];
+#pragma unroll
+            for (int q = 0; q < 16; ++q) { acc0[q] = 0.f; acc1[q] = 0.f; }
+            unsigned long long* o0 = (unsigned long long*)(U + (size_t)r0 * DM) + lane; unsigned long long* o1 = (unsigned long long*)(U + (size_t)(r0 + 1) * DM) + lane;
+#pragma unroll
+            for (int j = 0; j < 8; ++j) {
+                const f32x4 gv = *((const f32x4*)g + lane + 64 * j);
+                f32x4 u0 = v0[j] * rs0 * gv, u1 = v1[j] * rs1 * gv;
+                o0[64 * j] = (unsigned long long)pk2(u0.x, u0.y) | ((unsigned long long)pk2(u0.z, u0.w) << 32);
+                o1[64 * j] = (unsigned long long)pk2(u1.x, u1.y) | ((unsigned long long)pk2(u1.z, u1.w) << 32);
+#pragma unroll
+                for (int e = 0; e < 4; ++e) { const int k = 256 * j + 4 * lane + e; const f32x4* wp = (const f32x4*)(wr + (size_t)k * NIN);
+#pragma unroll
+                    for (int q4 = 0; q4 < 4; ++q4) { const f32x4 w = wp[q4];
+#pragma unroll
+                        for (int t = 0; t < 4; ++t) { acc0[q4 * 4 + t] += u0[e] * w[t]; acc1[q4 * 4 + t] += u1[e] * w[t]; } } }
+            }
+#pragma unroll
+            for (int q = 0; q < 16; ++q) { acc0[q] = wave_sum(acc0[q]); acc1[q] = wave_sum(acc1[q]); }
+            if (lane < 16) { float s = 0.f, t = 0.f;
+#pragma unroll
+                for (int q = 0; q < 16; ++q) { s = (lane == q) ? acc0[q] : s; t = (lane == q) ? acc1[q] : t; }
+                RA[(size_t)r0 * 16 + lane] = s; RA[(size_t)(r0 + 1) * 16 + lane] = t; }
+        }
+    }
+    {
+        bf16* PB = (bf16*)(ws + WS_PB); const int tid = gw * 64 + lane, NT = NGW * 64;
+        for (int i = tid; i < MR * (PLE / 4); i += NT) { const int r = i / (PLE / 4), c4 = i % (PLE / 4);
+            const float* src = r < MP ? a.in[I_PP] + (size_t)r * PLE : a.in[I_PS] + (size_t)(r - MP) * PLE;
+            const f32x4 v = *((const f32x4*)src + c4);
+            *((unsigned long long*)(PB + (size_t)r * PLE) + c4) = (unsigned long long)pk2(v.x, v.y) | ((unsigned long long)pk2(v.z, v.w) << 32); }
+        float* CT = (float*)(ws + WS_COS); float* ST = (float*)(ws + WS_SIN);
+        for (int i = tid; i < 2049 * 128; i += NT) { const int pr = i >> 7, ii = i & 127; const float pos = pr == 2048 ? 16384.f : (float)pr;
+            const float e = (float)ii / 127.0f; const float inv = 1.0f / powf(10000.0f, e); const float ang = pos * inv;
+            const double rev = (double)ang * 0.15915494309189533577; const float fr = (float)(rev - __builtin_rint(rev));
+            CT[i] = __builtin_amdgcn_cosf(fr); ST[i] = __builtin_amdgcn_sinf(fr); }
+    }
+}
+__device__ __forceinline__ void p1_prep(const Args& a, LAS unsigned char* lds, int vcu, int G, int gw, int NGW, int tid, int wave, int lane) {
+    unsigned char* ws = a.ws;
+    {
+        const float* RA = (const float*)(ws + WS_RA); float* EB = (float*)(ws + WS_EB); float* DL = (float*)(ws + WS_DLAST); const float* wup = a.in[I_WUP]; const float* bg = a.in[I_BGLA];
+        for (int it = vcu; it < 256; it += G) { const int g = it >> 1, c = (it & 1) * 512 + tid;
+            float w[16];
+#pragma unroll
+            for (int j = 0; j < 16; ++j) w[j] = wup[j * 1024 + c];
+            const float bias = bg[c]; float bc = 0.f;
+#pragma unroll 4
+            for (int t = 0; t < 64; ++t) { const int row = g * 64 + t; const float* ra = RA + (size_t)row * 16; float x = bias;
+#pragma unroll
+                for (int j = 0; j < 16; ++j) x += ra[j] * w[j];
+                bc += (fminf(x, 0.f) - __logf(1.0f + __expf(-fabsf(x)))) * (1.f / 16.f);
+                EB[(size_t)row * 1024 + c] = bc; }
+            DL[(size_t)g * 1024 + c] = __expf(bc); }
+    }
     LAS float* scr = (LAS float*)(lds + RING_OFF + wave * 16384);
     constexpr int I_IN = (DM / 64) * (NZ / 32), I_O = (DM / 64) * (DM / 32), I_G = I_O, I_P = (PLE / 64) * (DM / 32);
     constexpr int NITEMS = I_IN + I_O + I_G + I_P;
@@ -370,88 +511,7 @@
         if (r < I_G) { p0_transpose_item(a.in[I_WGATE], DM, DM, DM / 32, (bf16*)(ws + WS_WGATE), scr, r, lane, 1 << 30); continue; } r -= I_G;
         p0_transpose_item(a.in[I_WPP], PLE, DM, DM / 32, (bf16*)(ws + WS_WPP), scr, r, lane, 1 << 30);
     }
-    {
-        const float* g = a.in[I_NMIX]; const float* wr = a.in[I_WIN] + SRC_RA; bf16* U = (bf16*)(ws + WS_U); float* RA = (float*)(ws + WS_RA);
-        for (int rp = gw; rp < MR / 2; rp += NGW) {
-            const int r0 = 2 * rp;
-            const f32x4* x0 = (const f32x4*)xrow_ptr(a, r0) + lane; const f32x4* x1 = (const f32x4*)xrow_ptr(a, r0 + 1) + lane;
-            f32x4 v0[8], v1[8]; float s0 = 0.f, s1 = 0.f;
-#pragma unroll
-            for (int j = 0; j < 8; ++j) { v0[j] = x0[64 * j]; v1[j] = x1[64 * j];
-                s0 += (v0[j].x * v0[j].x + v0[j].y * v0[j].y) + (v0[j].z * v0[j].z + v0[j].w * v0[j].w);
-                s1 += (v1[j].x * v1[j].x + v1[j].y * v1[j].y) + (v1[j].z * v1[j].z + v1[j].w * v1[j].w); }
-            const float rs0 = rsqrtf(wave_sum(s0) * (1.f / DM) + EPS), rs1 = rsqrtf(wave_sum(s1) * (1.f / DM) + EPS);
-            float acc0[16], acc1[16];
-#pragma unroll
-            for (int q = 0; q < 16; ++q) { acc0[q] = 0.f; acc1[q] = 0.f; }
-            unsigned long long* o0 = (unsigned long long*)(U + (size_t)r0 * DM) + lane; unsigned long long* o1 = (unsigned long long*)(U + (size_t)(r0 + 1) * DM) + lane;
-#pragma unroll
-            for (int j = 0; j < 8; ++j) {
-                const f32x4 gv = *((const f32x4*)g + lane + 64 * j);
-                f32x4 u0 = v0[j] * rs0 * gv, u1 = v1[j] * rs1 * gv;
-                o0[64 * j] = (unsigned long long)pk2(u0.x, u0.y) | ((unsigned long long)pk2(u0.z, u0.w) << 32);
-                o1[64 * j] = (unsigned long long)pk2(u1.x, u1.y) | ((unsigned long long)pk2(u1.z, u1.w) << 32);
-#pragma unroll
-                for (int e = 0; e < 4; ++e) { const int k = 256 * j + 4 * lane + e; const f32x4* wp = (const f32x4*)(wr + (size_t)k * NIN);
-#pragma unroll
-                    for (int q4 = 0; q4 < 4; ++q4) { const f32x4 w = wp[q4];
-#pragma unroll
-                        for (int t = 0; t < 4; ++t) { acc0[q4 * 4 + t] += u0[e] * w[t]; acc1[q4 * 4 + t] += u1[e] * w[t]; } } }
-            }
-#pragma unroll
-            for (int q = 0; q < 16; ++q) { acc0[q] = wave_sum(acc0[q]); acc1[q] = wave_sum(acc1[q]); }
-            if (lane < 16) { float s = 0.f, t = 0.f;
-#pragma unroll
-                for (int q = 0; q < 16; ++q) { s = (lane == q) ? acc0[q] : s; t = (lane == q) ? acc1[q] : t; }
-                RA[(size_t)r0 * 16 + lane] = s; RA[(size_t)(r0 + 1) * 16 + lane] = t; }
-        }
-    }
-    {
-        bf16* PB = (bf16*)(ws + WS_PB); const int tid = gw * 64 + lane, NT = NGW * 64;
-        for (int i = tid; i < MR * (PLE / 4); i += NT) { const int r = i / (PLE / 4), c4 = i % (PLE / 4);
-            const float* src = r < MP ? a.in[I_PP] + (size_t)r * PLE : a.in[I_PS] + (size_t)(r - MP) * PLE;
-            const f32x4 v = *((const f32x4*)src + c4);
-            *((unsigned long long*)(PB + (size_t)r * PLE) + c4) = (unsigned long long)pk2(v.x, v.y) | ((unsigned long long)pk2(v.z, v.w) << 32); }
-        float* RT = (float*)(ws + WS_ROPE);
-        for (int i = tid; i < 2049 * 128; i += NT) { const int pr = i >> 7, ii = i & 127; const float pos = pr == 2048 ? 16384.f : (float)pr;
-            const float e = (float)ii / 127.0f; const float inv = 1.0f / powf(10000.0f, e); const float ang = pos * inv;
-            const double rev = (double)ang * 0.15915494309189533577; const float fr = (float)(rev - __builtin_rint(rev));
-            RT[2 * i] = __builtin_amdgcn_cosf(fr); RT[2 * i + 1] = __builtin_amdgcn_sinf(fr); }
-    }
-}
-
-__device__ __forceinline__ void p2_gate(const Args& a, int vcu, int G, int tid) {
-    unsigned char* ws = a.ws; bf16* Z = (bf16*)(ws + WS_Z); const float* RA = (const float*)(ws + WS_RA); float* DL = (float*)(ws + WS_DLAST);
-    const float* wup = a.in[I_WUP]; const float* bg = a.in[I_BGLA];
-    for (int it = vcu; it < 256; it += G) {
-        const int g = it >> 1, c = (it & 1) * 512 + tid;
-        float w[16];
-#pragma unroll
-        for (int j = 0; j < 16; ++j) w[j] = wup[j * 1024 + c];
-        const float bias = bg[c]; float bc = 0.f;
-        for (int t = 0; t < 64; ++t) { const int row = g * 64 + t; const float* ra = RA + (size_t)row * 16; float x = bias;
-#pragma unroll
-            for (int j = 0; j < 16; ++j) x += ra[j] * w[j];
-            bc += log_sigmoid(x) * (1.f / 16.f);
-            bf16* zq = Z + (size_t)row * NZ + ZQA + c; bf16* zk = Z + (size_t)row * NZ + ZKA + c;
-            const float q = bf2f(*zq), k = bf2f(*zk);
-            *zq = (bf16)f2bf(q * 0.0625f * expf(bc)); *zk = (bf16)f2bf(k * expf(-bc)); }
-        DL[(size_t)g * 1024 + c] = expf(bc);
-    }
-    const float* RT = (const float*)(ws + WS_ROPE);
-    for (int r = vcu; r < MP; r += G) {
-        const int pos = r & (SEQ - 1), t1 = (r & 63) + 1;
-#pragma unroll
-        for (int pp = 0; pp < 2; ++pp) { const int p = tid + 512 * pp, h = p >> 7, i = p & 127;
-            const float lg = logf(1.0f - exp2f(-5.0f - (float)h)); const float dq = expf(lg * (float)t1), dk = expf(-lg * (float)t1) * 0.0625f;
-            const float cs = RT[2 * (pos * 128 + i)], sn = RT[2 * (pos * 128 + i) + 1];
-            bf16* q1 = Z + (size_t)r * NZ + ZQB + h * 256 + i; bf16* k1 = Z + (size_t)r * NZ + ZKB + h * 256 + i;
-            const float qa = bf2f(q1[0]), qb = bf2f(q1[128]), ka = bf2f(k1[0]), kb = bf2f(k1[128]);
-            q1[0] = (bf16)f2bf((qa * cs - qb * sn) * dq); q1[128] = (bf16)f2bf((qa * sn + qb * cs) * dq);
-            k1[0] = (bf16)f2bf((ka * cs - kb * sn) * dk); k1[128] = (bf16)f2bf((ka * sn + kb * cs) * dk); }
-    }
-}
-
+}
 constexpr int QS_STR = 528, KT_STR = 144;
 constexpr int R_QS = 0, R_KS = 33792, R_KT = 67584, R_VT = 104448, R_AS = 113664, R_ST = 122880, R_END = 156672;
 static_assert(R_END <= MISC_OFF, "recurrence LDS map");
@@ -539,28 +599,38 @@
     }
 }
 
+__device__ __forceinline__ float slab_sum(const float* SL, int ld, int b, int col) { float s = 0.f;
+#pragma unroll
+    for (int ks = 0; ks < NSPLIT; ++ks) s += SL[(size_t)(ks * 128 + b) * ld + col];
+    return s; }
+__device__ __forceinline__ f32x4 slab_sum4(const float* SL, int ld, int b, int col) { f32x4 s = (f32x4){0.f, 0.f, 0.f, 0.f};
+#pragma unroll
+    for (int ks = 0; ks < NSPLIT; ++ks) s += *(const f32x4*)(SL + (size_t)(ks * 128 + b) * ld + col);
+    return s; }
 __device__ __forceinline__ void p3_decode(const Args& a, LAS unsigned char* lds, int vcu, int G, int tid) {
-    unsigned char* ws = a.ws; const bf16* Z = (const bf16*)(ws + WS_Z); const float* RA = (const float*)(ws + WS_RA); const float* RT = (const float*)(ws + WS_ROPE);
+    unsigned char* ws = a.ws; const float* ZS = (const float*)(ws + WS_ZSLAB); const float* RA = (const float*)(ws + WS_RA); const float* CT = (const float*)(ws + WS_COS) + 2048 * 128; const float* ST = (const float*)(ws + WS_SIN) + 2048 * 128;
     const float* sgla = a.in[I_SGLA]; const float* sret = a.in[I_SRET];
     asm volatile("" : "+s"(sgla), "+s"(sret));
     LAS float* sa = (LAS float*)lds; LAS float* sq = sa + 256; LAS float* sk = sq + 256; LAS float* red = sk + 256;
     for (int item = vcu; item < 1536; item += G) {
         const bool gla = item < 512; const int it = gla ? item : item - 512;
         const int b = gla ? it >> 2 : it >> 3, h = gla ? it & 3 : it & 7, row = MP + b;
-        const bf16* zr = Z + (size_t)row * NZ;
         __syncthreads();
-        if (gla) { if (tid < 256) { const int c = h * 256 + tid; float x = a.in[I_BGLA][c];
+        if (gla) { const int c = h * 256 + (tid & 255);
+            if (tid < 256) { float x = a.in[I_BGLA][c];
 #pragma unroll
                 for (int j = 0; j < 16; ++j) x += RA[(size_t)row * 16 + j] * a.in[I_WUP][j * 1024 + c];
-                sa[tid] = expf(log_sigmoid(x) * (1.f / 16.f)); sq[tid] = bf2f(zr[ZQA + c]) * 0.0625f; sk[tid] = bf2f(zr[ZKA + c]); } }
-        else { if (tid < 128) { const int i = tid; const float cs = RT[2 * (2048 * 128 + i)], sn = RT[2 * (2048 * 128 + i) + 1];
-                const float qa = bf2f(zr[ZQB + h * 256 + i]), qb = bf2f(zr[ZQB + h * 256 + 128 + i]), ka = bf2f(zr[ZKB + h * 256 + i]), kb = bf2f(zr[ZKB + h * 256 + 128 + i]);
+                sa[tid] = expf(log_sigmoid(x) * (1.f / 16.f)); sq[tid] = slab_sum(ZS, NZ, b, ZQA + c) * 0.0625f; }
+            else sk[tid - 256] = slab_sum(ZS, NZ, b, ZKA + c); }
+        else { const int wh = tid >> 7, i = tid & 127;
+            red[tid] = slab_sum(ZS, NZ, b, (wh < 2 ? ZQB : ZKB) + h * 256 + (wh & 1) * 128 + i);
+            __syncthreads();
+            if (tid < 128) { const float cs = CT[i], sn = ST[i]; const float qa = red[i], qb = red[128 + i], ka = red[256 + i], kb = red[384 + i];
                 sq[i] = qa * cs - qb * sn; sq[i + 128] = qa * sn + qb * cs; sk[i] = (ka * cs - kb * sn) * 0.0625f; sk[i + 128] = (ka * sn + kb * cs) * 0.0625f; } }
         __syncthreads();
         const int dv = gla ? 512 : 256, ngrp = gla ? 4 : 8, rows = gla ? 64 : 32, dg = gla ? (tid & 127) : (tid & 63), cg = gla ? (tid >> 7) : (tid >> 6);
         const float gam = 1.0f - exp2f(-5.0f - (float)h);
-        const v2u vraw = *(const v2u*)(zr + (gla ? ZVA + h * 512 : ZVB + h * 256) + 4 * dg);
-        const f32x4 v4 = (f32x4){bflo(vraw.x), bfhi(vraw.x), bflo(vraw.y), bfhi(vraw.y)};
+        const f32x4 v4 = slab_sum4(ZS, NZ, b, (gla ? ZVA + h * 512 : ZVB + h * 256) + 4 * dg);
         const size_t sbase = (size_t)(b * (gla ? 4 : 8) + h) * 256 * dv + 4 * dg;
         const float* Sin = (gla ? sgla : sret) + sbase; float* Sout = a.out + (gla ? OUT_GLA_S : OUT_RET_S) + sbase;
         f32x4 oacc = (f32x4){0.f, 0.f, 0.f, 0.f};
@@ -572,6 +642,7 @@
             for (int u = 0; u < 8; ++u) { const int c = c0 + u; const float ac = gla ? sa[c] : gam; const f32x4 sn = sv[u] * ac + v4 * sk[c];
                 *(f32x4*)(Sout + (size_t)c * dv) = sn; oacc += sn * sq[c]; }
         }
+        __syncthreads();
         *(LAS f32x4*)(red + cg * 512 + 4 * dg) = oacc;
         __syncthreads();
         if (tid < dv / 4) { f32x4 s = (f32x4){0.f, 0.f, 0.f, 0.f};
@@ -581,10 +652,22 @@
     __syncthreads();
 }
 
-__device__ __forceinline__ void p4_merge(const Args& a, int gw, int NGW, int lane) {
-    unsigned char* ws = a.ws; const bf16* Z = (const bf16*)(ws + WS_Z); const float* OA = (const float*)(ws + WS_OA); const float* OB = (const float*)(ws + WS_OB); bf16* MG = (bf16*)(ws + WS_MERGED);
+__device__ __forceinline__ void p4_merge(const Args& a, LAS unsigned char* lds, int vcu, int G, int gw, int NGW, int wave, int lane) {
+    unsigned char* ws = a.ws; const bf16* Z = (const bf16*)(ws + WS_Z); const float* ZS = (const float*)(ws + WS_ZSLAB); const float* OA = (const float*)(ws + WS_OA); const float* OB = (const float*)(ws + WS_OB); bf16* MG = (bf16*)(ws + WS_MERGED);
     const float* gn = a.in[I_GNORM];
-    for (int r = gw; r < MR; r += NGW) {
+    for (int b = vcu; b < MS; b += G) { const int r = MP + b, col = 256 * wave + 4 * lane; LAS float* red = (LAS float*)lds;
+        const f32x4 oa = *(const f32x4*)(OA + (size_t)r * DM + col), ob = *(const f32x4*)(OB + (size_t)r * DM + col);
+        const f32x4 gav = slab_sum4(ZS, NZ, b, ZGA + col), gbv = slab_sum4(ZS, NZ, b, ZGB + col), mav = slab_sum4(ZS, NZ, b, ZMA + col), mbv = slab_sum4(ZS, NZ, b, ZMB + col);
+        const float sa2 = wave_sum((oa.x * oa.x + oa.y * oa.y) + (oa.z * oa.z + oa.w * oa.w)), sb2 = wave_sum((ob.x * ob.x + ob.y * ob.y) + (ob.z * ob.z + ob.w * ob.w));
+        __syncthreads(); if (lane == 0) red[wave] = sa2; __syncthreads();
+        const float ra = rsqrtf((red[wave & ~1] + red[wave | 1]) * (1.f / 512.f) + EPS), rb = rsqrtf(sb2 * (1.f / 256.f) + EPS);
+        const f32x4 gnv = *(const f32x4*)(gn + (col & 511)); float o[4];
+#pragma unroll
+        for (int e = 0; e < 4; ++e) { const float na = oa[e] * ra * gnv[e], nb = ob[e] * rb;
+            o[e] = sigm(mav[e]) * (na * gav[e] * sigm(gav[e])) + sigm(mbv[e]) * (nb * gbv[e] * sigm(gbv[e])); }
+        v2u w; w.x = pk2(o[0], o[1]); w.y = pk2(o[2], o[3]);
+        *(v2u*)(MG + (size_t)r * DM + col) = w; }
+    for (int r = gw; r < MP; r += NGW) {
         f32x4 oa[8], ob[8]; float sa2[8], sb2[8];
 #pragma unroll
         for (int j = 0; j < 8; ++j) { oa[j] = *(const f32x4*)(OA + (size_t)r * DM + 256 * j + 4 * lane); ob[j] = *(const f32x4*)(OB + (size_t)r * DM + 256 * j + 4 * lane);
@@ -609,8 +692,20 @@
             *(v2u*)(MG + (size_t)r * DM + col) = w; }
     }
 }
-__device__ __forceinline__ void p6_norm_bf16(const float* H, const float* g, bf16* HN, int nrows, int gw, int NGW, int lane) {
-    for (int r = gw; r < nrows; r += NGW) { const f32x4* x = (const f32x4*)(H + (size_t)r * DM) + lane; f32x4 v[8]; float s = 0.f;
+__device__ __forceinline__ float block_sum8(LAS float* red, float v, int wave, int lane) { v = wave_sum(v); __syncthreads(); if (lane == 0) red[wave] = v; __syncthreads();
+    float s = 0.f;
+#pragma unroll
+    for (int w = 0; w < 8; ++w) s += red[w];
+    return s; }
+__device__ __forceinline__ void p6_norm_bf16(const Args& a, LAS unsigned char* lds, int vcu, int G, int gw, int NGW, int wave, int lane) {
+    unsigned char* ws = a.ws; float* H = (float*)(ws + WS_H); const float* SL = (const float*)(ws + WS_SLAB2); bf16* HN = (bf16*)(ws + WS_HN); const float* g = a.in[I_NPLE];
+    for (int b = vcu; b < MS; b += G) { const int r = MP + b, col = 256 * wave + 4 * lane;
+        const f32x4 v = *(const f32x4*)(a.in[I_XS] + (size_t)b * DM + col) + slab_sum4(SL, DM, b, col);
+        *(f32x4*)(H + (size_t)r * DM + col) = v;
+        const float rs = rsqrtf(block_sum8((LAS float*)lds, (v.x * v.x + v.y * v.y) + (v.z * v.z + v.w * v.w), wave, lane) * (1.f / DM) + EPS);
+        const f32x4 u = v * rs * *(const f32x4*)(g + col);
+        *(unsigned long long*)(HN + (size_t)r * DM + col) = (unsigned long long)pk2(u.x, u.y) | ((unsigned long long)pk2(u.z, u.w) << 32); }
+    for (int r = gw; r < MP; r += NGW) { const f32x4* x = (const f32x4*)(H + (size_t)r * DM) + lane; f32x4 v[8]; float s = 0.f;
 #pragma unroll
         for (int j = 0; j < 8; ++j) { v[j] = x[64 * j]; s += (v[j].x * v[j].x + v[j].y * v[j].y) + (v[j].z * v[j].z + v[j].w * v[j].w); }
         const float rs = rsqrtf(wave_sum(s) * (1.f / DM) + EPS);
@@ -619,8 +714,15 @@
         for (int j = 0; j < 8; ++j) { const f32x4 gv = *((const f32x4*)g + lane + 64 * j); const f32x4 u = v[j] * rs * gv;
             o[64 * j] = (unsigned long long)pk2(u.x, u.y) | ((unsigned long long)pk2(u.z, u.w) << 32); } }
 }
-__device__ __forceinline__ void p8_norm_inplace(float* Y, const float* g, int nrows, int gw, int NGW, int lane) {
-    for (int r = gw; r < nrows; r += NGW) { f32x4* x = (f32x4*)(Y + (size_t)r * DM) + lane; f32x4 v[8]; float s = 0.f;
+__device__ __forceinline__ void p8_norm_final(const Args& a, LAS unsigned char* lds, int vcu, int G, int gw, int NGW, int wave, int lane) {
+    unsigned char* ws = a.ws; const float* H = (const float*)(ws + WS_H); const float* PPb = (const float*)(ws + WS_PP); const float* SL = (const float*)(ws + WS_SLAB2); const float* g = a.in[I_NFIN]; float* Y = a.out + OUT_Y;
+    for (int b = vcu; b < MS; b += G) { const int r = MP + b, col = 256 * wave + 4 * lane;
+        const f32x4 lg = slab_sum4(SL, DM, b, col), hv = *(const f32x4*)(H + (size_t)r * DM + col), pv = *(const f32x4*)(PPb + (size_t)r * DM + col); f32x4 v;
+#pragma unroll
+        for (int e = 0; e < 4; ++e) v[e] = hv[e] + pv[e] / (1.f + __expf(-lg[e]));
+        const float rs = rsqrtf(block_sum8((LAS float*)lds, (v.x * v.x + v.y * v.y) + (v.z * v.z + v.w * v.w), wave, lane) * (1.f / DM) + EPS);
+        *(f32x4*)(Y + (size_t)r * DM + col) = v * rs * *(const f32x4*)(g + col); }
+    for (int r = gw; r < MP; r += NGW) { f32x4* x = (f32x4*)(Y + (size_t)r * DM) + lane; f32x4 v[8]; float s = 0.f;
 #pragma unroll
         for (int j = 0; j < 8; ++j) { v[j] = x[64 * j]; s += (v[j].x * v[j].x + v[j].y * v[j].y) + (v[j].z * v[j].z + v[j].w * v[j].w); }
         const float rs = rsqrtf(wave_sum(s) * (1.f / DM) + EPS);
@@ -643,38 +745,38 @@
     const int lo = args.ph_lo, hi = args.ph_hi;
 #define IN(k) (lo <= (k) && (k) < hi)
 #define SEAM(k) do { if (N_LAUNCHES == 1 && IN(k) && IN((k) + 1)) xcd_barrier(bar); } while (0)
-    if (IN(0)) p0_prologue(args, lds, gw, NGW, wave, lane);
+    if (IN(0)) p0_rows(args, gw, NGW, lane);
     SEAM(0);
-    if (IN(1)) {
-        pg8::Gemm g{(const pg8::bf16_t*)(ws + WS_U), (const pg8::bf16_t*)(ws + WS_WIN), MPAD, NZ, DM}; pg8::StaticOrder S; S.init(MPAD, NZ, G, bx);
-        pg8::EpiZ E{(pg8::bf16_t*)(ws + WS_Z), NZ};
-        pg8::gemm_phase<pg8::EpiZ, pg8::StaticOrder, true, true>(lds + RING_OFF, g, S, E);
-    }
+    if (IN(1)) p1_prep(args, lds, vcu, G, gw, NGW, tid, wave, lane);
     SEAM(1);
-    if (IN(2)) p2_gate(args, vcu, G, tid);
+    if (IN(2)) {
+        pg8::Gemm g{(const pg8::bf16_t*)(ws + WS_U), (const pg8::bf16_t*)(ws + WS_WIN), MPAD, NZ, DM}; pg8::SplitOrder S; S.init(MP / 256, NZ / 256, DM / 64, NSPLIT, 1, G, bx);
+        pg8::EpiZ E{(pg8::bf16_t*)(ws + WS_Z), NZ, (float*)(ws + WS_ZSLAB), (const float*)(ws + WS_EB), (const float*)(ws + WS_COS), (const float*)(ws + WS_SIN)};
+        pg8::gemm_phase<pg8::EpiZ, pg8::SplitOrder, true, true>(lds + RING_OFF, g, S, E);
+    }
     SEAM(2);
-    if (IN(3)) { p3_recurrence(args, lds, vcu, G, tid, wave, lane); p3_decode(args, lds, vcu, G, tid); }
+    if (IN(3)) { for (int rep = 0; rep < REP3A; ++rep) p3_recurrence(args, lds, vcu, G, tid, wave, lane); for (int rep = 0; rep < REP3B; ++rep) p3_decode(args, lds, vcu, G, tid); }
     SEAM(3);
-    if (IN(4)) p4_merge(args, gw, NGW, lane);
+    if (IN(4)) p4_merge(args, lds, vcu, G, gw, NGW, wave, lane);
     SEAM(4);
-    if (IN(5)) {
-        { pg8::Gemm g{(const pg8::bf16_t*)(ws + WS_MERGED), (const pg8::bf16_t*)(ws + WS_WOUT), MPAD, DM, DM}; pg8::StaticOrder S; S.init(MPAD, DM, G, bx);
-          pg8::EpiResid E{args.in[I_XP], args.in[I_XS], (float*)(ws + WS_H)};
-          pg8::gemm_phase<pg8::EpiResid, pg8::StaticOrder, true, true>(lds + RING_OFF, g, S, E); }
-        { pg8::Gemm g{(const pg8::bf16_t*)(ws + WS_PB), (const pg8::bf16_t*)(ws + WS_WPP), MPAD, DM, PLE}; pg8::StaticOrder S; S.init(MPAD, DM, G, bx);
+    if (IN(5)) for (int rep = 0; rep < REP5; ++rep) {
+        { pg8::Gemm g{(const pg8::bf16_t*)(ws + WS_MERGED), (const pg8::bf16_t*)(ws + WS_WOUT), MPAD, DM, DM}; pg8::SplitOrder S; S.init(MP / 256, DM / 256, DM / 64, NSPLIT, 1, G, bx);
+          pg8::EpiResid E{args.in[I_XP], args.in[I_XS], (float*)(ws + WS_H), (float*)(ws + WS_SLAB2)};
+          pg8::gemm_phase<pg8::EpiResid, pg8::SplitOrder, true, true>(lds + RING_OFF, g, S, E); }
+        { pg8::Gemm g{(const pg8::bf16_t*)(ws + WS_PB), (const pg8::bf16_t*)(ws + WS_WPP), MPAD, DM, PLE}; pg8::SplitOrder S; S.init(MP / 256, DM / 256, PLE / 64, 1, 0, G, bx);
           pg8::EpiF32 E{(float*)(ws + WS_PP)};
-          pg8::gemm_phase<pg8::EpiF32, pg8::StaticOrder, true, true>(lds + RING_OFF, g, S, E); }
+          pg8::gemm_phase<pg8::EpiF32, pg8::SplitOrder, true, true>(lds + RING_OFF, g, S, E); }
     }
     SEAM(5);
-    if (IN(6)) p6_norm_bf16((const float*)(ws + WS_H), args.in[I_NPLE], (bf16*)(ws + WS_HN), MPAD, gw, NGW, lane);
+    if (IN(6)) for (int rep = 0; rep < REP6; ++rep) p6_norm_bf16(args, lds, vcu, G, gw, NGW, wave, lane);
     SEAM(6);
-    if (IN(7)) {
-        pg8::Gemm g{(const pg8::bf16_t*)(ws + WS_HN), (const pg8::bf16_t*)(ws + WS_WGATE), MPAD, DM, DM}; pg8::StaticOrder S; S.init(MPAD, DM, G, bx);
-        pg8::EpiGate E{(const float*)(ws + WS_H), (const float*)(ws + WS_PP), args.out + OUT_Y};
-        pg8::gemm_phase<pg8::EpiGate, pg8::StaticOrder, true, true>(lds + RING_OFF, g, S, E);
+    if (IN(7)) for (int rep = 0; rep < REP7; ++rep) {
+        pg8::Gemm g{(const pg8::bf16_t*)(ws + WS_HN), (const pg8::bf16_t*)(ws + WS_WGATE), MPAD, DM, DM}; pg8::SplitOrder S; S.init(MP / 256, DM / 256, DM / 64, NSPLIT, 1, G, bx);
+        pg8::EpiGate E{(const float*)(ws + WS_H), (const float*)(ws + WS_PP), args.out + OUT_Y, (float*)(ws + WS_SLAB2)};
+        pg8::gemm_phase<pg8::EpiGate, pg8::SplitOrder, true, true>(lds + RING_OFF, g, S, E);
     }
     SEAM(7);
-    if (IN(8)) p8_norm_inplace(args.out + OUT_Y, args.in[I_NFIN], MR, gw, NGW, lane);
+    if (IN(8)) p8_norm_final(args, lds, vcu, G, gw, NGW, wave, lane);
 #undef IN
 #undef SEAM
 }
@@ -694,6 +796,8 @@
     Args a{};
     for (int i = 0; i < 16; ++i) a.in[i] = (const float*)d_in[i];
     a.out = (float*)d_out; a.ws = (unsigned char*)d_ws;
+    if (PROBE_PHASE >= 0) { a.ph_lo = PROBE_PHASE; a.ph_hi = PROBE_PHASE + 1; a.li = 0; hipLaunchKernelGGL(fwd_kernel, dim3(grid), dim3(NWAVES * 64), LDS_BYTES, stream, a);
+        (void)hipMemsetAsync((char*)d_ws + WS_CTL, 0, CTL_ZERO_BYTES, stream); }
     for (int li = 0; li < N_LAUNCHES; ++li) {
         a.ph_lo = (N_LAUNCHES == PER_PHASE) ? li : 0; a.ph_hi = (N_LAUNCHES == PER_PHASE) ? li + 1 : PER_PHASE; a.li = li;
         hipLaunchKernelGGL(fwd_kernel, dim3(grid), dim3(NWAVES * 64), LDS_BYTES, stream, a);
```

Result: faster. 1.549 ms (-5.5%).
